# Kernel optimization log

Hardware: AMD Instinct MI355X
Metric: run time of the kernel (lower is better)

The kernel has to match this reference:

```python
"""One hybrid decoder layer: sandwich-RMSNorm + adaLN-conditioned single mixer sub-layer
with two parallel token mixers (NSA sparse attention, sliding-window GQA with sinks),
each widened with a SiLU gate path, projected to D_MODEL, merged by per-channel sigmoid
gates, then one output projection. ALiBi positions everywhere.

Inputs:  x (BATCH, SEQ, D_MODEL) f32, c (BATCH, D_MODEL) f32, per-layer params stacked on a
         leading DEPTH axis.
Output:  (BATCH, SEQ, D_MODEL).
"""
import jax, jax.numpy as jnp
from jax import lax
import numpy as np

D_MODEL = 1024
BATCH = 4
SEQ = 4096
DEPTH = 1

HEAD_DIM = 64
NSA_HEADS = 8
NSA_KV_HEADS = 2
SWA_HEADS = 8
SWA_KV_HEADS = 2
CMP_BLOCK = 32
CMP_STRIDE = 16
CMP_HIDDEN = 256
SLC_BLOCK = 64
N_SELECT = 16
NSA_WINDOW = 512
SWA_WINDOW = 128
Q_BLOCK = 128
RMS_EPS = 1e-6
NEG = -1e30
BIG = 1e30
NSA_WIDTH = NSA_HEADS * HEAD_DIM
SWA_WIDTH = SWA_HEADS * HEAD_DIM
KV_NSA = NSA_KV_HEADS * HEAD_DIM
KV_SWA = SWA_KV_HEADS * HEAD_DIM
SPLIT_SIZES = (NSA_WIDTH, 2 * KV_NSA, 2 * KV_NSA, 2 * KV_NSA, 3 * NSA_HEADS, NSA_WIDTH,
               SWA_WIDTH, 2 * KV_SWA, SWA_WIDTH, 2 * D_MODEL)
D_IN = sum(SPLIT_SIZES)


def split_points():
    pts, acc = [], 0
    for s in SPLIT_SIZES[:-1]:
        acc += s
        pts.append(acc)
    return pts


def alibi_slopes(n, n_kv):
    s = 2.0 ** (-8.0 * (np.arange(n) + 1) / n)
    return jnp.asarray(s, dtype=jnp.float32).reshape(n_kv, n // n_kv)


def rms_norm(x, g):
    xf = x.astype(jnp.float32)
    y = xf * lax.rsqrt(jnp.mean(xf * xf, axis=-1, keepdims=True) + RMS_EPS)
    return (y * g.astype(jnp.float32)).astype(x.dtype)


def q_heads(t, n_kv, r):
    B, S, _ = t.shape
    return t.reshape(B, S, n_kv, r, HEAD_DIM).transpose(0, 2, 3, 1, 4)


def kv_heads(t, n_kv):
    B, S, _ = t.shape
    return t.reshape(B, S, n_kv, HEAD_DIM).transpose(0, 2, 1, 3)


def merge_heads(o):
    B, G, r, S, dh = o.shape
    return o.transpose(0, 3, 1, 2, 4).reshape(B, S, G * r * dh)


def banded_attention(q, k, v, slopes, window, sinks=None):
    """Causal sliding-window GQA over 128-query blocks; keys t-window+1..t; ALiBi; optional sinks."""
    B, G, r, S, dh = q.shape
    nprev = window // Q_BLOCK
    nqb = S // Q_BLOCK
    lk = (nprev + 1) * Q_BLOCK
    pad = nprev * Q_BLOCK
    kp = jnp.pad(k, ((0, 0), (0, 0), (pad, 0), (0, 0)))
    vp = jnp.pad(v, ((0, 0), (0, 0), (pad, 0), (0, 0)))
    idx = jnp.arange(nqb)[:, None] * Q_BLOCK + jnp.arange(lk)[None, :]
    kb = kp[:, :, idx].astype(jnp.float32)
    vb = vp[:, :, idx].astype(jnp.float32)
    qb = q.reshape(B, G, r, nqb, Q_BLOCK, dh).astype(jnp.float32)
    s = jnp.einsum('bgrnqd,bgnkd->bgrnqk', qb, kb) * (dh ** -0.5)
    qpos = jnp.arange(nqb)[:, None] * Q_BLOCK + jnp.arange(Q_BLOCK)[None, :]
    kpos = idx - pad
    dist = qpos[:, :, None] - kpos[:, None, :]
    valid = (dist >= 0) & (dist < window) & (kpos[:, None, :] >= 0)
    s = s - slopes[None, :, :, None, None, None] * dist.astype(jnp.float32)
    s = jnp.where(valid, s, NEG)
    if sinks is not None:
        sink = jnp.broadcast_to(sinks.astype(jnp.float32).reshape(1, G, r, 1, 1, 1), s.shape[:-1] + (1,))
        p = jax.nn.softmax(jnp.concatenate([s, sink], axis=-1), axis=-1)[..., :-1]
    else:
        p = jax.nn.softmax(s, axis=-1)
    o = jnp.einsum('bgrnqk,bgnkd->bgrnqd', p, vb)
    return o.reshape(B, G, r, S, dh).astype(q.dtype)


def compress_blocks(t, pe, w1, w2):
    """NSA compression: overlapping blocks (len CMP_BLOCK, stride CMP_STRIDE) + intra-block
    position embedding, flattened and mapped by an MLP to one token. t (B,G,S,dh) -> (B,G,nc,dh)."""
    B, G, S, dh = t.shape
    nc = (S - CMP_BLOCK) // CMP_STRIDE + 1
    idx = jnp.arange(nc)[:, None] * CMP_STRIDE + jnp.arange(CMP_BLOCK)[None, :]
    blk = t[:, :, idx] + pe
    flat = blk.reshape(B, G, nc, CMP_BLOCK * dh)
    return jax.nn.silu(flat @ w1) @ w2


def compressed_attention(q, kc, vc, slopes):
    """Attention over compressed tokens; block i visible once its last token i*d+l-1 <= t."""
    B, G, r, S, dh = q.shape
    nc = kc.shape[2]
    s = jnp.einsum('bgrqd,bgcd->bgrqc', q.astype(jnp.float32), kc.astype(jnp.float32)) * (dh ** -0.5)
    end = jnp.arange(nc) * CMP_STRIDE + CMP_BLOCK - 1
    dist = jnp.arange(S)[:, None] - end[None, :]
    valid = dist >= 0
    s = s - slopes[None, :, :, None, None] * dist.astype(jnp.float32)
    s = jnp.where(valid, s, NEG)
    p = jax.nn.softmax(s, axis=-1) * jnp.any(valid, axis=-1)[:, None].astype(jnp.float32)
    o = jnp.einsum('bgrqc,bgcd->bgrqd', p, vc.astype(jnp.float32))
    return o.astype(q.dtype), p


def select_blocks(p_cmp):
    """NSA block importance from compressed-attention probs (summed over the GQA group),
    p_slc[j] = sum_{m<l'/d} sum_{n<l/d} p_cmp[(l'/d) j - m - n]; forced initial + 2 local blocks;
    per-query top-n selection. Returns (B,G,S,n_sel) int32 block indices."""
    p = p_cmp.sum(axis=2)
    S, nc = p.shape[2], p.shape[3]
    nsb = S // SLC_BLOCK
    ratio = SLC_BLOCK // CMP_STRIDE
    span = CMP_BLOCK // CMP_STRIDE
    offs = (jnp.arange(ratio)[:, None] + jnp.arange(span)[None, :]).reshape(-1)
    cidx = ratio * jnp.arange(nsb)[:, None] - offs[None, :]
    ok = (cidx >= 0) & (cidx < nc)
    imp = jnp.where(ok, p[..., jnp.clip(cidx, 0, nc - 1)], 0.0).sum(axis=-1)
    cur = jnp.arange(S) // SLC_BLOCK
    j = jnp.arange(nsb)
    causal = j[None, :] <= cur[:, None]
    forced = (j[None, :] == 0) | (j[None, :] == cur[:, None]) | (j[None, :] == cur[:, None] - 1)
    score = jnp.where(causal & forced, BIG, jnp.where(causal, imp, NEG))
    _, idx = lax.top_k(score, min(N_SELECT, nsb))
    return idx


def selected_attention(q, k, v, blk_idx, slopes):
    """Attention over the GATHERED selected blocks of each query, swept over 128-query blocks."""
    B, G, r, S, dh = q.shape
    nsb = S // SLC_BLOCK
    n_sel = blk_idx.shape[-1]
    nqc = S // Q_BLOCK
    kb = k.reshape(B, G, nsb, SLC_BLOCK, dh)
    vb = v.reshape(B, G, nsb, SLC_BLOCK, dh)
    qc = q.reshape(B, G, r, nqc, Q_BLOCK, dh).transpose(3, 0, 1, 2, 4, 5)
    ic = blk_idx.reshape(B, G, nqc, Q_BLOCK, n_sel).transpose(2, 0, 1, 3, 4)
    qpos = jnp.arange(S).reshape(nqc, Q_BLOCK)
    gather = jax.vmap(jax.vmap(lambda blocks, ix: blocks[ix]))

    def one_block(args):
        q_i, ix, qp = args
        k_sel = gather(kb, ix).astype(jnp.float32)
        v_sel = gather(vb, ix).astype(jnp.float32)
        kpos = ix[..., None] * SLC_BLOCK + jnp.arange(SLC_BLOCK)
        dist = (qp[None, None, :, None, None] - kpos)[:, :, None]
        s = jnp.einsum('bgrqd,bgqnkd->bgrqnk', q_i.astype(jnp.float32), k_sel) * (dh ** -0.5)
        s = s - slopes[None, :, :, None, None, None] * dist.astype(jnp.float32)
        s = jnp.where(dist >= 0, s, NEG).reshape(B, G, r, Q_BLOCK, n_sel * SLC_BLOCK)
        p = jax.nn.softmax(s, axis=-1)
        return jnp.einsum('bgrqk,bgqkd->bgrqd', p, v_sel.reshape(B, G, Q_BLOCK, n_sel * SLC_BLOCK, dh))

    o = lax.map(one_block, (qc, ic, qpos))
    return o.transpose(1, 2, 3, 0, 4, 5).reshape(B, G, r, S, dh).astype(q.dtype)


def setup_inputs(seed: int = 0) -> dict:
    key = jax.random.key(seed)
    ks = jax.random.split(key, 20)
    D, L, dh = D_MODEL, DEPTH, HEAD_DIM
    nrm = lambda k, shape, fan: jax.random.normal(k, shape, jnp.float32) * (fan ** -0.5)
    return {
        'x': jax.random.normal(ks[0], (BATCH, SEQ, D), jnp.float32),
        'c': jax.random.normal(ks[1], (BATCH, D), jnp.float32),
        'w_ada': nrm(ks[2], (L, D, 3 * D), D) * 0.5,
        'b_ada': 0.01 * jax.random.normal(ks[3], (L, 3 * D), jnp.float32),
        'g_pre': 1.0 + 0.05 * jax.random.normal(ks[4], (L, D), jnp.float32),
        'g_post': 1.0 + 0.05 * jax.random.normal(ks[5], (L, D), jnp.float32),
        'w_in': nrm(ks[6], (L, D, D_IN), D),
        'pe_cmp_k': 0.02 * jax.random.normal(ks[7], (L, CMP_BLOCK, dh), jnp.float32),
        'pe_cmp_v': 0.02 * jax.random.normal(ks[8], (L, CMP_BLOCK, dh), jnp.float32),
        'w_cmp_k1': nrm(ks[9], (L, CMP_BLOCK * dh, CMP_HIDDEN), CMP_BLOCK * dh),
        'w_cmp_k2': nrm(ks[10], (L, CMP_HIDDEN, dh), CMP_HIDDEN),
        'w_cmp_v1': nrm(ks[11], (L, CMP_BLOCK * dh, CMP_HIDDEN), CMP_BLOCK * dh),
        'w_cmp_v2': nrm(ks[12], (L, CMP_HIDDEN, dh), CMP_HIDDEN),
        'w_o_nsa': nrm(ks[13], (L, NSA_WIDTH, D), NSA_WIDTH),
        'w_o_swa': nrm(ks[14], (L, SWA_WIDTH, D), SWA_WIDTH),
        'w_out': nrm(ks[15], (L, D, D), D),
        'sinks': jax.random.normal(ks[16], (L, SWA_HEADS), jnp.float32),
    }


def reference(x, c, w_ada, b_ada, g_pre, g_post, w_in, pe_cmp_k, pe_cmp_v, w_cmp_k1, w_cmp_k2,
              w_cmp_v1, w_cmp_v2, w_o_nsa, w_o_swa, w_out, sinks):
    B, S, D = x.shape
    ra = NSA_HEADS // NSA_KV_HEADS
    rb = SWA_HEADS // SWA_KV_HEADS
    slopes_a = alibi_slopes(NSA_HEADS, NSA_KV_HEADS)
    slopes_b = alibi_slopes(SWA_HEADS, SWA_KV_HEADS)
    pts = split_points()
    for l in range(DEPTH):
        mod = c @ w_ada[l] + b_ada[l]
        shift, scale, gate = jnp.split(mod, 3, axis=-1)
        h = rms_norm(x, g_pre[l]) * (1.0 + scale[:, None, :]) + shift[:, None, :]
        proj = h @ w_in[l]
        q_a, kv_c, kv_s, kv_w, g_nsa, z_a, q_b, kv_b, z_b, merge = jnp.split(proj, pts, axis=-1)

        qa = q_heads(q_a, NSA_KV_HEADS, ra)
        kc_raw, vc_raw = jnp.split(kv_c, 2, axis=-1)
        ks_, vs_ = jnp.split(kv_s, 2, axis=-1)
        kw_, vw_ = jnp.split(kv_w, 2, axis=-1)
        kc = compress_blocks(kv_heads(kc_raw, NSA_KV_HEADS), pe_cmp_k[l], w_cmp_k1[l], w_cmp_k2[l])
        vc = compress_blocks(kv_heads(vc_raw, NSA_KV_HEADS), pe_cmp_v[l], w_cmp_v1[l], w_cmp_v2[l])
        o_cmp, p_cmp = compressed_attention(qa, kc, vc, slopes_a)
        blk_idx = select_blocks(p_cmp)
        o_slc = selected_attention(qa, kv_heads(ks_, NSA_KV_HEADS), kv_heads(vs_, NSA_KV_HEADS), blk_idx, slopes_a)
        o_win = banded_attention(qa, kv_heads(kw_, NSA_KV_HEADS), kv_heads(vw_, NSA_KV_HEADS), slopes_a, NSA_WINDOW)
        gts = jax.nn.sigmoid(g_nsa.reshape(B, S, 3, NSA_KV_HEADS, ra)).transpose(2, 0, 3, 4, 1)[..., None]
        o_a = gts[0] * o_cmp + gts[1] * o_slc + gts[2] * o_win
        y_a = (merge_heads(o_a) * jax.nn.silu(z_a)) @ w_o_nsa[l]

        qb = q_heads(q_b, SWA_KV_HEADS, rb)
        kb_, vb_ = jnp.split(kv_b, 2, axis=-1)
        o_b = banded_attention(qb, kv_heads(kb_, SWA_KV_HEADS), kv_heads(vb_, SWA_KV_HEADS), slopes_b,
                               SWA_WINDOW, sinks=sinks[l])
        y_b = (merge_heads(o_b) * jax.nn.silu(z_b)) @ w_o_swa[l]

        m_a, m_b = jnp.split(merge, 2, axis=-1)
        y = (jax.nn.sigmoid(m_a) * y_a + jax.nn.sigmoid(m_b) * y_b) @ w_out[l]
        x = x + gate[:, None, :] * rms_norm(y, g_post[l])
    return x
```

## Files before the change

### kernel.hip

```cpp
#include <hip/hip_runtime.h>
#include <hip/hip_cooperative_groups.h>
#include <cstdio>
namespace cg = cooperative_groups;

typedef unsigned short u16;
using bf16x8 = __attribute__((ext_vector_type(8))) short;
using bf16x4 = __attribute__((ext_vector_type(4))) short;
using f32x4 = __attribute__((ext_vector_type(4))) float;
using u32x4 = __attribute__((ext_vector_type(4))) unsigned;
using u32x2 = __attribute__((ext_vector_type(2))) unsigned;
typedef __bf16 bf16x2_t __attribute__((ext_vector_type(2)));
typedef float f32x2_t __attribute__((ext_vector_type(2)));

#define DI __device__ __forceinline__
#define MFMA16(a, b, c) __builtin_amdgcn_mfma_f32_16x16x32_bf16((a), (b), (c), 0, 0, 0)

constexpr int T_TOK = 16384, SEQ = 4096, DM = 1024, LDP = 4352, NIN = 5248;
constexpr float NEGF = -1e30f;
constexpr int C_QA = 0, C_KC = 512, C_ZA = 768, C_QB = 1280, C_ZB = 1792, C_MA = 2304, C_MB = 3328;

constexpr size_t OFF_P = 0;
constexpr size_t OFF_H = OFF_P + (size_t)T_TOK * LDP * 2;
constexpr size_t OFF_U = OFF_H + 33554432;
constexpr size_t OFF_VTS = OFF_U + 33554432;
constexpr size_t OFF_VTW = OFF_VTS + 4194304;
constexpr size_t OFF_VTB = OFF_VTW + 4194304;
constexpr size_t OFF_KS = OFF_VTB + 4194304;
constexpr size_t OFF_KW = OFF_KS + 4194304;
constexpr size_t OFF_KB = OFF_KW + 4194304;
constexpr size_t OFF_WTIN = OFF_KB + 4194304;
constexpr size_t OFF_WTOA = OFF_WTIN + (size_t)NIN * 1024 * 2;
constexpr size_t OFF_WTOB = OFF_WTOA + 1048576;
constexpr size_t OFF_WTOUT = OFF_WTOB + 1048576;
constexpr size_t OFF_WT1K = OFF_WTOUT + 2097152;
constexpr size_t OFF_WT1V = OFF_WT1K + 1048576;
constexpr size_t OFF_WT2K = OFF_WT1V + 1048576;
constexpr size_t OFF_WT2V = OFF_WT2K + 32768;
constexpr size_t OFF_KC = OFF_WT2V + 32768;
constexpr size_t OFF_VCT = OFF_KC + 262144;
constexpr size_t OFF_GN = OFF_VCT + 262144;
constexpr size_t OFF_MOD = OFF_GN + 1048576;
constexpr size_t OFF_BIAS1 = OFF_MOD + 49152;
constexpr size_t OFF_BAR = OFF_BIAS1 + 2048;
constexpr size_t OFF_MODP = OFF_BAR + 256;
constexpr size_t OFF_BIASP = OFF_MODP + 8 * 4 * 3072 * 4;
constexpr size_t WS_NEED = OFF_BIASP + 2 * 32 * 256 * 4;
static_assert(WS_NEED <= 268435456, "workspace layout exceeds 256 MiB");

struct Params {
  const float *x, *c, *w_ada, *b_ada, *g_pre, *g_post, *w_in, *pe_k, *pe_v, *w1k, *w2k, *w1v, *w2v,
      *w_o_nsa, *w_o_swa, *w_out, *sinks;
  float* out;
  char* ws;
};

DI unsigned pack2(float a, float b) {
  f32x2_t v = {a, b};
  bf16x2_t r = __builtin_convertvector(v, bf16x2_t);
  return __builtin_bit_cast(unsigned, r);
}
DI float bf2f(u16 h) { return __uint_as_float(((unsigned)h) << 16); }
DI float bflo(unsigned u) { return __uint_as_float(u << 16); }
DI float bfhi(unsigned u) { return __uint_as_float(u & 0xffff0000u); }
DI float sigmoidf_(float x) { return __builtin_amdgcn_rcpf(1.f + __expf(-x)); }
DI float siluf_(float x) { return x * __builtin_amdgcn_rcpf(1.f + __expf(-x)); }
DI float wave_sum(float v) {
#pragma unroll
  for (int o = 32; o >= 1; o >>= 1) v += __shfl_xor(v, o);
  return v;
}
DI int map_col(int n, int mode) {
  if (mode == 0) return n;
  if (n < 1280) return n;
  if (n < 5120) return n + 24;
  if (n < 5144) return 1280 + (n - 5120);
  return -1;
}
struct TDesc { const float* src; u16* dst; int K, N, kt, nt, mode; };

__device__ void phase0(const Params& p, char* smem) {
  const int half = threadIdx.x >> 8, t = threadIdx.x & 255;
  float* fs = (float*)smem + half * 4352;
  constexpr int N_IN = 16 * 82, N_OA = 8 * 16, N_OUT = 16 * 16, N_1 = 32 * 4, N_2 = 4, N_ADA = 384, N_B = 64;
  constexpr int E0 = N_IN, E1 = E0 + N_OA, E2 = E1 + N_OA, E3 = E2 + N_OUT, E4 = E3 + N_1, E5 = E4 + N_1,
                E6 = E5 + N_2, E7 = E6 + N_2, E8 = E7 + N_ADA, E9 = E8 + N_B;
  const int stride = gridDim.x * 2;
  const int rounds = (E9 + stride - 1) / stride;
  for (int it = 0; it < rounds; ++it) {
    const int item = it * stride + blockIdx.x * 2 + half;
    int kind = 3;
    TDesc d{};
    if (item < E7) {
      kind = 0;
      if (item < E0) d = TDesc{p.w_in, (u16*)(p.ws + OFF_WTIN), 1024, 5144, item / 82, item % 82, 1};
      else if (item < E1) { int i = item - E0; d = TDesc{p.w_o_nsa, (u16*)(p.ws + OFF_WTOA), 512, 1024, i / 16, i % 16, 0}; }
      else if (item < E2) { int i = item - E1; d = TDesc{p.w_o_swa, (u16*)(p.ws + OFF_WTOB), 512, 1024, i / 16, i % 16, 0}; }
      else if (item < E3) { int i = item - E2; d = TDesc{p.w_out, (u16*)(p.ws + OFF_WTOUT), 1024, 1024, i / 16, i % 16, 0}; }
      else if (item < E4) { int i = item - E3; d = TDesc{p.w1k, (u16*)(p.ws + OFF_WT1K), 2048, 256, i / 4, i % 4, 0}; }
      else if (item < E5) { int i = item - E4; d = TDesc{p.w1v, (u16*)(p.ws + OFF_WT1V), 2048, 256, i / 4, i % 4, 0}; }
      else if (item < E6) { int i = item - E5; d = TDesc{p.w2k, (u16*)(p.ws + OFF_WT2K), 256, 64, i, 0, 0}; }
      else { int i = item - E6; d = TDesc{p.w2v, (u16*)(p.ws + OFF_WT2V), 256, 64, i, 0, 0}; }
    } else if (item < E8) kind = 1;
    else if (item < E9) kind = 2;

    if (kind == 0) {
      const int tx = t & 63, ty = t >> 6;
      const int k0 = d.kt * 64, n0 = d.nt * 64;
      const int sc = map_col(n0 + tx, d.mode);
#pragma unroll
      for (int i = 0; i < 16; ++i) {
        int k = ty + 4 * i;
        fs[k * 65 + tx] = (sc >= 0) ? d.src[(size_t)(k0 + k) * d.N + sc] : 0.f;
      }
    } else if (kind == 1) {
      const int ai = item - E7, q = ai / 48;
      int n0 = (ai % 48) * 64, col = t & 63, kg = t >> 6;
      float a0 = 0.f, a1 = 0.f, a2 = 0.f, a3 = 0.f;
#pragma unroll 8
      for (int i = 0; i < 32; ++i) {
        const int k = q * 128 + kg + 4 * i;
        float w = p.w_ada[(size_t)k * 3072 + n0 + col];
        a0 += p.c[k] * w; a1 += p.c[1024 + k] * w; a2 += p.c[2048 + k] * w; a3 += p.c[3072 + k] * w;
      }
      fs[(kg * 4 + 0) * 64 + col] = a0; fs[(kg * 4 + 1) * 64 + col] = a1;
      fs[(kg * 4 + 2) * 64 + col] = a2; fs[(kg * 4 + 3) * 64 + col] = a3;
    }
    __syncthreads();
    if (kind == 0) {
      const int k0 = d.kt * 64, n0 = d.nt * 64;
      const int c2 = t & 31, r = t >> 5;
#pragma unroll
      for (int i = 0; i < 8; ++i) {
        int rr = r + 8 * i;
        unsigned v = pack2(fs[(2 * c2) * 65 + rr], fs[(2 * c2 + 1) * 65 + rr]);
        *(unsigned*)(d.dst + (size_t)(n0 + rr) * d.K + k0 + 2 * c2) = v;
      }
    } else if (kind == 1) {
      const int ai = item - E7, q = ai / 48;
      int n0 = (ai % 48) * 64, col = t & 63, b = t >> 6;
      float s = fs[(0 * 4 + b) * 64 + col] + fs[(1 * 4 + b) * 64 + col] + fs[(2 * 4 + b) * 64 + col] +
                fs[(3 * 4 + b) * 64 + col];
      ((float*)(p.ws + OFF_MODP))[(q * 4 + b) * 3072 + n0 + col] = s;
    } else if (kind == 2) {
      const int bi = item - E8, kv = bi >> 5, kc = bi & 31;
      const float* pe = (kv ? p.pe_v : p.pe_k) + kc * 64;
      const float* w1 = (kv ? p.w1v : p.w1k) + (size_t)kc * 64 * 256;
      float a = 0.f;
#pragma unroll 16
      for (int k = 0; k < 64; ++k) a += pe[k] * w1[(size_t)k * 256 + t];
      ((float*)(p.ws + OFF_BIASP))[(kv * 32 + kc) * 256 + t] = a;
    }
    __syncthreads();
  }
}

DI float mod_value(const Params& p, int b, int idx) {
  const float* mp = (const float*)(p.ws + OFF_MODP) + b * 3072 + idx;
  float s = p.b_ada[idx];
#pragma unroll
  for (int q = 0; q < 8; ++q) s += mp[q * 4 * 3072];
  return s;
}
__device__ void phase1(const Params& p, char* smem) {
  const int t = threadIdx.x, lane = t & 63, wave = t >> 6;
  float* gs = (float*)smem;
  float* sh = gs + 1024;
  u16* H = (u16*)(p.ws + OFF_H);
  for (int row0 = blockIdx.x * 64; row0 < T_TOK; row0 += gridDim.x * 64) {
    const int b = row0 >> 12;
    __syncthreads();
    for (int c = t; c < 1024; c += 512) {
      sh[c] = mod_value(p, b, c);
      gs[c] = p.g_pre[c] * (1.f + mod_value(p, b, 1024 + c));
    }
    __syncthreads();
#pragma unroll 2
    for (int rr = 0; rr < 8; ++rr) {
      const int row = row0 + wave * 8 + rr;
      const float4* xr = (const float4*)(p.x + (size_t)row * 1024);
      float4 v[4];
      float ss = 0.f;
#pragma unroll
      for (int i = 0; i < 4; ++i) {
        v[i] = xr[lane + 64 * i];
        ss += v[i].x * v[i].x + v[i].y * v[i].y + v[i].z * v[i].z + v[i].w * v[i].w;
      }
      ss = wave_sum(ss);
      const float rstd = rsqrtf(ss * (1.f / 1024.f) + 1e-6f);
#pragma unroll
      for (int i = 0; i < 4; ++i) {
        const int cidx = lane + 64 * i;
        float4 g = ((const float4*)gs)[cidx];
        float4 s4 = ((const float4*)sh)[cidx];
        float h0 = v[i].x * rstd * g.x + s4.x;
        float h1 = v[i].y * rstd * g.y + s4.y;
        float h2 = v[i].z * rstd * g.z + s4.z;
        float h3 = v[i].w * rstd * g.w + s4.w;
        u32x2 o = {pack2(h0, h1), pack2(h2, h3)};
        *(u32x2*)(H + (size_t)row * 1024 + cidx * 4) = o;
      }
    }
  }
}
constexpr int G_STAGE = 32768;
constexpr int SMEM_BYTES = 139264;

DI void glds16(const void* g, char* lds_wave_base) {
  __builtin_amdgcn_global_load_lds((const unsigned*)g, (unsigned*)lds_wave_base, 16, 0, 0);
}
DI int swz_g(int x) { return (0x78 >> (2 * x)) & 3; }

DI void zero_acc84(f32x4 (&acc)[8][4]) {
#pragma unroll
  for (int i = 0; i < 8; ++i)
#pragma unroll
    for (int j = 0; j < 4; ++j) acc[i][j] = (f32x4){0.f, 0.f, 0.f, 0.f};
}
DI void zero_acc(f32x4 (&acc)[4][4]) {
#pragma unroll
  for (int i = 0; i < 4; ++i)
#pragma unroll
    for (int j = 0; j < 4; ++j) acc[i][j] = (f32x4){0.f, 0.f, 0.f, 0.f};
}

template <bool HASMID, class Geom, class Mid, class Epi>
DI void gemm_stream(const Geom& geom, const Mid& mid, const Epi& epi, char* smem) {
  constexpr int NK = 32;
  const int t = threadIdx.x, lane = t & 63, wave = __builtin_amdgcn_readfirstlane(t >> 6);
  const int wm = wave >> 2, wn = wave & 3, quad = lane >> 4, l15 = lane & 15;
  const int total = geom.count() * NK;
  const int lr = lane >> 2;
  const int lc = ((lane & 3) ^ swz_g((lane >> 4) & 3)) * 8;

  auto issue = [&](int g, int stg) {
    const int tile = geom.tile_of(g >> 5), kt = g & (NK - 1);
    const u16 *a, *b;
    int lda, ldb;
    geom.ptrs(tile, kt, a, lda, b, ldb);
    char* st = smem + stg * G_STAGE + wave * 4096;
    const u16* src = (wave < 4) ? a + (size_t)(wave * 64 + lr) * lda + lc : b + (size_t)((wave - 4) * 64 + lr) * ldb + lc;
    const int ld = (wave < 4) ? lda : ldb;
#pragma unroll
    for (int i = 0; i < 4; ++i) glds16(src + (size_t)(i * 16) * ld, st + i * 1024);
  };

  __syncthreads();
  if (total > 0) { issue(0, 0); issue(1, 1); issue(2, 2); }
  f32x4 acc[8][4];
  zero_acc84(acc);
  const int rpos = (quad ^ swz_g(l15 >> 2)) * 16;
  const int aoff = (wm * 128 + l15) * 64 + rpos;
  const int boff = 16384 + (wn * 64 + l15) * 64 + rpos;
  int sidx = 0, g = 0;
  auto step = [&]() {
    if (g + 2 < total) asm volatile("s_waitcnt vmcnt(8)" ::: "memory");
    else if (g + 1 < total) asm volatile("s_waitcnt vmcnt(4)" ::: "memory");
    else asm volatile("s_waitcnt vmcnt(0)" ::: "memory");
    asm volatile("s_waitcnt lgkmcnt(0)" ::: "memory");
    __builtin_amdgcn_s_barrier();
    if (g + 3 < total) issue(g + 3, (sidx + 3) & 3);
    const char* st = smem + sidx * G_STAGE;
    bf16x8 bfr[4], af[8];
#pragma unroll
    for (int j = 0; j < 4; ++j) bfr[j] = *(const bf16x8*)(st + boff + j * 1024);
#pragma unroll
    for (int i = 0; i < 8; ++i) af[i] = *(const bf16x8*)(st + aoff + i * 1024);
#pragma unroll
    for (int i = 0; i < 8; ++i)
#pragma unroll
      for (int j = 0; j < 4; ++j) acc[i][j] = MFMA16(bfr[j], af[i], acc[i][j]);
    sidx = (sidx + 1) & 3;
    ++g;
  };
  const int ntile = geom.count();
  for (int tj = 0; tj < ntile; ++tj) {
    const int tile = geom.tile_of(tj);
    for (int kt = 0; kt < NK / 2; ++kt) step();
    if (HASMID) mid(tile, acc);
    for (int kt = NK / 2; kt < NK; ++kt) step();
    epi(tile, acc);
    zero_acc84(acc);
  }
  __syncthreads();
}

struct Geom2 {
  const u16 *H, *W;
  DI int count() const {
    if (gridDim.x != 256) return ((int)blockIdx.x < 1280) ? (1279 - (int)blockIdx.x) / (int)gridDim.x + 1 : 0;
    return 5;
  }
  DI int tile_of(int j) const {
    if (gridDim.x != 256) return blockIdx.x + j * gridDim.x;
    const int x = blockIdx.x & 7, s = blockIdx.x >> 3;
    return (8 * x + (s & 7)) * 20 + 4 * j + (s >> 3);
  }
  DI void ptrs(int tile, int kt, const u16*& a, int& lda, const u16*& b, int& ldb) const {
    const int m0 = (tile / 20) * 256, n0 = (tile % 20) * 256;
    a = H + (size_t)m0 * 1024 + kt * 32; lda = 1024;
    b = W + (size_t)n0 * 1024 + kt * 32; ldb = 1024;
  }
};

__device__ void phase2(const Params& p, char* smem) {
  Geom2 geom{(const u16*)(p.ws + OFF_H), (const u16*)(p.ws + OFF_WTIN)};
  u16* P = (u16*)(p.ws + OFF_P);
  char* ws = p.ws;
  const int t = threadIdx.x, lane = t & 63, wave = t >> 6, wm = wave >> 2, wn = wave & 3, quad_ = lane >> 4,
            l15_ = lane & 15;
  auto epi = [&](int tile, f32x4 (&acc)[8][4]) {
    int l15 = l15_, quad = quad_;
    asm volatile("" : "+v"(l15), "+v"(quad));
    const int m0 = (tile / 20) * 256, n0 = (tile % 20) * 256;
    const int nc0 = n0 + wn * 64, cg = nc0 >> 6;
    const bool vgrp = (cg == 14) || (cg == 15) || (cg == 18) || (cg == 19) || (cg == 38) || (cg == 39);
    if (vgrp) {
      u16* VT = (u16*)(ws + (cg < 16 ? OFF_VTS : (cg < 20 ? OFF_VTW : OFF_VTB)));
      const int grp = cg & 1;
      const int b = m0 >> 12;
#pragma unroll
      for (int i = 0; i < 8; ++i)
#pragma unroll
        for (int j = 0; j < 4; ++j) {
          const int tok = m0 + wm * 128 + i * 16 + l15;
          const int s = tok & 4095;
          const int d = j * 16 + quad * 4;
          u16* dst = VT + (size_t)(b * 2 + grp) * (64 * 4096) + (size_t)(s >> 5) * 2048 + d * 32 + (s & 31);
          unsigned p01 = pack2(acc[i][j][0], acc[i][j][1]), p23 = pack2(acc[i][j][2], acc[i][j][3]);
          dst[0] = (u16)(p01 & 0xffffu);
          dst[32] = (u16)(p01 >> 16);
          dst[64] = (u16)(p23 & 0xffffu);
          dst[96] = (u16)(p23 >> 16);
        }
    } else {
      int mode;
      u16* dstb;
      int dld;
      const int bgrow = (m0 >> 12) * 2;
      if (cg < 8) { mode = 1; dstb = P + C_QA + cg * 64; dld = LDP; }
      else if (cg < 12) { mode = 0; dstb = P + C_KC + (cg - 8) * 64; dld = LDP; }
      else if (cg < 20) {
        mode = 0;
        dstb = (u16*)(ws + (cg < 16 ? OFF_KS : OFF_KW)) + (size_t)(bgrow + (cg & 1)) * 4096 * 64 - (size_t)(m0 & ~4095) * 64;
        dld = 64;
      }
      else if (cg < 28) { mode = 2; dstb = P + C_ZA + (cg - 20) * 64; dld = LDP; }
      else if (cg < 36) { mode = 1; dstb = P + C_QB + (cg - 28) * 64; dld = LDP; }
      else if (cg < 40) {
        mode = 0;
        dstb = (u16*)(ws + OFF_KB) + (size_t)(bgrow + (cg & 1)) * 4096 * 64 - (size_t)(m0 & ~4095) * 64;
        dld = 64;
      }
      else if (cg < 48) { mode = 2; dstb = P + C_ZB + (cg - 40) * 64; dld = LDP; }
      else { mode = 3; dstb = P + C_MA + (cg - 48) * 64; dld = LDP; }
      const bool lin_one = (mode == 3), use_sig = (mode >= 2);
      const float mul = (mode == 1) ? 0.125f * 1.44269504f : 1.f;
#pragma unroll
      for (int i = 0; i < 8; ++i)
#pragma unroll
        for (int j = 0; j < 4; ++j) {
          const int tok = m0 + wm * 128 + i * 16 + l15;
          const int n = j * 16 + quad * 4;
          const float a0 = acc[i][j][0], a1 = acc[i][j][1], a2 = acc[i][j][2], a3 = acc[i][j][3];
          const float s0 = sigmoidf_(a0), s1 = sigmoidf_(a1), s2 = sigmoidf_(a2), s3 = sigmoidf_(a3);
          const float v0 = (lin_one ? 1.f : a0 * mul) * (use_sig ? s0 : 1.f);
          const float v1 = (lin_one ? 1.f : a1 * mul) * (use_sig ? s1 : 1.f);
          const float v2 = (lin_one ? 1.f : a2 * mul) * (use_sig ? s2 : 1.f);
          const float v3 = (lin_one ? 1.f : a3 * mul) * (use_sig ? s3 : 1.f);
          u32x2 o = {pack2(v0, v1), pack2(v2, v3)};
          *(u32x2*)(dstb + (size_t)tok * dld + n) = o;
        }
    }
  };
  auto nomid = [](int, f32x4 (&)[8][4]) {};
  gemm_stream<false>(geom, nomid, epi, smem);

  const int l15 = l15_, quad = quad_;
  {
    const u16* H = geom.H;
    const u16* Wg = geom.W + (size_t)5120 * 1024;
    u16* GN = (u16*)(ws + OFF_GN);
    const int nwv = gridDim.x * 8;
    for (int it = blockIdx.x * 8 + wave; it < 1024; it += nwv) {
      const int tok0 = it * 16;
      f32x4 c0 = (f32x4){0.f, 0.f, 0.f, 0.f}, c1 = c0;
      const u16* hp = H + (size_t)(tok0 + l15) * 1024 + quad * 8;
      const u16* wp = Wg + (size_t)l15 * 1024 + quad * 8;
#pragma unroll 8
      for (int ks = 0; ks < 32; ++ks) {
        bf16x8 hf = *(const bf16x8*)(hp + ks * 32);
        bf16x8 w0 = *(const bf16x8*)(wp + ks * 32);
        bf16x8 w1 = *(const bf16x8*)(wp + 16 * 1024 + ks * 32);
        c0 = MFMA16(w0, hf, c0);
        c1 = MFMA16(w1, hf, c1);
      }
      u32x2 o0 = {pack2(sigmoidf_(c0[0]), sigmoidf_(c0[1])), pack2(sigmoidf_(c0[2]), sigmoidf_(c0[3]))};
      u32x2 o1 = {pack2(sigmoidf_(c1[0]), sigmoidf_(c1[1])), pack2(sigmoidf_(c1[2]), sigmoidf_(c1[3]))};
      *(u32x2*)(GN + (size_t)(tok0 + l15) * 32 + quad * 4) = o0;
      *(u32x2*)(GN + (size_t)(tok0 + l15) * 32 + 16 + quad * 4) = o1;
    }
  }
}

__device__ void phase3(const Params& p, char* smem) {
  const u16* P = (const u16*)(p.ws + OFF_P);
  const float* bias1 = (const float*)(p.ws + OFF_BIASP);
  const int t = threadIdx.x, lane = t & 63, wave = t >> 6, quad = lane >> 4, l15 = lane & 15;
  u16* hs = (u16*)smem;
  for (int item = blockIdx.x; item < 256; item += gridDim.x) {
    const int kv = item >> 7, bg = (item >> 4) & 7, ct = item & 15;
    const int b = bg >> 1, g = bg & 1, c0 = ct * 16;
    const u16* Wt1 = (const u16*)(p.ws + (kv ? OFF_WT1V : OFF_WT1K));
    const u16* Wt2 = (const u16*)(p.ws + (kv ? OFF_WT2V : OFF_WT2K));
    const int col0 = C_KC + kv * 128 + g * 64;
    const int crow = c0 + l15;
    f32x4 acc[2];
    acc[0] = (f32x4){0.f, 0.f, 0.f, 0.f};
    acc[1] = acc[0];
    const u16* wb = Wt1 + (size_t)(wave * 32 + l15) * 2048 + quad * 8;
#pragma unroll 8
    for (int ks = 0; ks < 64; ++ks) {
      int tokl = 16 * crow + (ks >> 1);
      tokl = tokl > 4095 ? 4095 : tokl;
      bf16x8 af = *(const bf16x8*)(P + (size_t)(b * 4096 + tokl) * LDP + col0 + (ks & 1) * 32 + quad * 8);
#pragma unroll
      for (int j = 0; j < 2; ++j) {
        bf16x8 bfr = *(const bf16x8*)(wb + (size_t)(j * 16) * 2048 + ks * 32);
        acc[j] = MFMA16(af, bfr, acc[j]);
      }
    }
    __syncthreads();
#pragma unroll
    for (int j = 0; j < 2; ++j) {
      const int n = wave * 32 + j * 16 + l15;
      float bb = 0.f;
#pragma unroll 8
      for (int kc = 0; kc < 32; ++kc) bb += bias1[(kv * 32 + kc) * 256 + n];
#pragma unroll
      for (int r = 0; r < 4; ++r) {
        float hval = siluf_(acc[j][r] + bb);
        hs[(quad * 4 + r) * 264 + n] = (u16)(pack2(hval, 0.f) & 0xffffu);
      }
    }
    __syncthreads();
    if (wave < 4) {
      f32x4 o = (f32x4){0.f, 0.f, 0.f, 0.f};
#pragma unroll
      for (int ks = 0; ks < 8; ++ks) {
        bf16x8 hf = *(const bf16x8*)(hs + l15 * 264 + ks * 32 + quad * 8);
        bf16x8 wf = *(const bf16x8*)(Wt2 + (size_t)(wave * 16 + l15) * 256 + ks * 32 + quad * 8);
        if (kv == 0) o = MFMA16(wf, hf, o);
        else o = MFMA16(hf, wf, o);
      }
      if (kv == 0) {
        u16* KC = (u16*)(p.ws + OFF_KC);
        const int c = c0 + l15;
        u32x2 ov = {pack2(o[0], o[1]), pack2(o[2], o[3])};
        if (c == 255) ov = (u32x2){0u, 0u};
        *(u32x2*)(KC + (size_t)(bg * 256 + c) * 64 + wave * 16 + quad * 4) = ov;
      } else {
        u16* VCT = (u16*)(p.ws + OFF_VCT);
        const int cb = c0 + quad * 4;
        float o3 = (cb + 3 == 255) ? 0.f : o[3];
        u32x2 ov = {pack2(o[0], o[1]), pack2(o[2], o3)};
        *(u32x2*)(VCT + (size_t)(bg * 64 + wave * 16 + l15) * 256 + cb) = ov;
      }
    }
  }
}

struct QF {
  const char* base;
  DI bf16x8 get(int nt, int kk) const {
    int off = (nt * 2 + kk) * 1024;
    asm volatile("" : "+v"(off));
    return *(const bf16x8*)(base + off);
  }
};

DI void load_q(QF& qf, char* qslot, const u16* P, int tokbase, int qcol, int lane) {
  const u16* q = P + (size_t)(tokbase + (lane & 15)) * LDP + qcol + (lane >> 4) * 8;
  char* dst = qslot + lane * 16;
#pragma unroll
  for (int nt = 0; nt < 4; ++nt) {
    *(bf16x8*)(dst + (nt * 2 + 0) * 1024) = *(const bf16x8*)(q + nt * 64);
    *(bf16x8*)(dst + (nt * 2 + 1) * 1024) = *(const bf16x8*)(q + nt * 64 + 32);
  }
  qf.base = dst;
}

DI void qk_step(const QF& qf, const u16* kptr, size_t kstride, int lane, f32x4 (&s)[2][4]) {
#pragma unroll
  for (int kt2 = 0; kt2 < 2; ++kt2) {
    const u16* kp = kptr + (size_t)(kt2 * 16 + (lane & 15)) * kstride + (lane >> 4) * 8;
    bf16x8 k0 = *(const bf16x8*)(kp), k1 = *(const bf16x8*)(kp + 32);
#pragma unroll
    for (int nt = 0; nt < 4; ++nt) {
      f32x4 z = (f32x4){0.f, 0.f, 0.f, 0.f};
      z = MFMA16(k0, qf.get(nt, 0), z);
      s[kt2][nt] = MFMA16(k1, qf.get(nt, 1), z);
    }
  }
}

DI void pv_step(const bf16x8 (&pf)[4], const u16* vtptr, size_t vtstride, int lane, f32x4 (&o)[4][4]) {
#pragma unroll
  for (int dt = 0; dt < 4; ++dt) {
    const u16* vp = vtptr + (size_t)(dt * 16 + (lane & 15)) * vtstride + (lane >> 4) * 4;
    bf16x4 lo = *(const bf16x4*)vp, hi = *(const bf16x4*)(vp + 16);
    bf16x8 vf = __builtin_shufflevector(lo, hi, 0, 1, 2, 3, 4, 5, 6, 7);
#pragma unroll
    for (int nt = 0; nt < 4; ++nt) o[dt][nt] = MFMA16(vf, pf[nt], o[dt][nt]);
  }
}

DI bf16x8 pack8(const float (&pv)[8]) {
  unsigned a = pack2(pv[0], pv[1]), b = pack2(pv[2], pv[3]), c = pack2(pv[4], pv[5]), d = pack2(pv[6], pv[7]);
  u32x4 u = {a, b, c, d};
  return __builtin_bit_cast(bf16x8, u);
}

DI float ex2(float x) { return __builtin_amdgcn_exp2f(x); }

struct KV { bf16x8 kf[2][2]; const u16* vp; };
DI void load_kv(KV& kv, const u16* kptr, size_t kstride, const u16* vtptr, size_t vtstride, int lane) {
#pragma unroll
  for (int kt2 = 0; kt2 < 2; ++kt2) {
    const u16* kp = kptr + (size_t)(kt2 * 16 + (lane & 15)) * kstride + (lane >> 4) * 8;
    kv.kf[kt2][0] = *(const bf16x8*)(kp);
    kv.kf[kt2][1] = *(const bf16x8*)(kp + 32);
  }
  kv.vp = vtptr + (size_t)(lane & 15) * vtstride + (lane >> 4) * 4;
}

template <class MaskF>
DI void attn_compute(const QF& qf, const KV& kv, size_t vtstride, const float (&slope)[4], float (&m)[4],
                     float (&l)[4], f32x4 (&o)[4][4], bool allvalid, MaskF maskf) {
  bf16x8 vf[4];
#pragma unroll
  for (int dt = 0; dt < 4; ++dt) {
    const u16* vp = kv.vp + (size_t)(dt * 16) * vtstride;
    bf16x4 lo = *(const bf16x4*)vp, hi = *(const bf16x4*)(vp + 16);
    vf[dt] = __builtin_shufflevector(lo, hi, 0, 1, 2, 3, 4, 5, 6, 7);
  }
  float fd[8];
  bool valid[8];
#pragma unroll
  for (int kt2 = 0; kt2 < 2; ++kt2)
#pragma unroll
    for (int r = 0; r < 4; ++r) maskf(kt2, r, fd[kt2 * 4 + r], valid[kt2 * 4 + r]);
  bf16x8 pf[4];
#pragma unroll
  for (int nt = 0; nt < 4; ++nt) {
    f32x4 s0 = (f32x4){0.f, 0.f, 0.f, 0.f}, s1 = s0;
    const bf16x8 q0 = qf.get(nt, 0), q1 = qf.get(nt, 1);
    s0 = MFMA16(kv.kf[0][0], q0, s0);
    s0 = MFMA16(kv.kf[0][1], q1, s0);
    s1 = MFMA16(kv.kf[1][0], q0, s1);
    s1 = MFMA16(kv.kf[1][1], q1, s1);
    float sv[8];
    float mx = NEGF;
    if (allvalid) {
#pragma unroll
      for (int r = 0; r < 4; ++r) {
        sv[r] = s0[r] - slope[nt] * fd[r];
        sv[4 + r] = s1[r] - slope[nt] * fd[4 + r];
        mx = fmaxf(mx, fmaxf(sv[r], sv[4 + r]));
      }
    } else {
#pragma unroll
      for (int r = 0; r < 4; ++r) {
        sv[r] = valid[r] ? s0[r] - slope[nt] * fd[r] : NEGF;
        sv[4 + r] = valid[4 + r] ? s1[r] - slope[nt] * fd[4 + r] : NEGF;
        mx = fmaxf(mx, fmaxf(sv[r], sv[4 + r]));
      }
    }
    if (__any(mx > m[nt] + 8.f)) {
      mx = fmaxf(mx, __shfl_xor(mx, 16));
      mx = fmaxf(mx, __shfl_xor(mx, 32));
      const float mnew = fmaxf(m[nt], mx);
      const float alpha = ex2(m[nt] - mnew);
      m[nt] = mnew;
      l[nt] *= alpha;
#pragma unroll
      for (int dt = 0; dt < 4; ++dt) o[dt][nt] *= alpha;
    }
    float pv[8];
    float ps = 0.f;
    if (allvalid) {
#pragma unroll
      for (int i = 0; i < 8; ++i) {
        pv[i] = ex2(sv[i] - m[nt]);
        ps += pv[i];
      }
    } else {
#pragma unroll
      for (int i = 0; i < 8; ++i) {
        pv[i] = valid[i] ? ex2(sv[i] - m[nt]) : 0.f;
        ps += pv[i];
      }
    }
    l[nt] += ps;
    pf[nt] = pack8(pv);
  }
#pragma unroll
  for (int dt = 0; dt < 4; ++dt)
#pragma unroll
    for (int nt = 0; nt < 4; ++nt) o[dt][nt] = MFMA16(vf[dt], pf[nt], o[dt][nt]);
}

template <class NextF, class LoadF, class CompF>
DI void attn_pipeline(NextF next, LoadF load, CompF comp) {
  int k0 = next();
  if (k0 < 0) return;
  KV cur;
  load(cur, k0);
  while (true) {
    const int k1 = next();
    KV nxt = cur;
    if (k1 >= 0) load(nxt, k1);
    comp(cur, k0);
    if (k1 < 0) break;
    cur = nxt;
    k0 = k1;
  }
}

DI void softmax_step(f32x4 (&s)[2][4], float (&m)[4], float (&l)[4], f32x4 (&o)[4][4], bf16x8 (&pf)[4]) {
#pragma unroll
  for (int nt = 0; nt < 4; ++nt) {
    float mx = NEGF;
#pragma unroll
    for (int kt2 = 0; kt2 < 2; ++kt2)
#pragma unroll
      for (int r = 0; r < 4; ++r) mx = fmaxf(mx, s[kt2][nt][r]);
    mx = fmaxf(mx, __shfl_xor(mx, 16));
    mx = fmaxf(mx, __shfl_xor(mx, 32));
    const float mnew = fmaxf(m[nt], mx);
    const float alpha = __expf(m[nt] - mnew);
    m[nt] = mnew;
    float pv[8];
    float ps = 0.f;
#pragma unroll
    for (int kt2 = 0; kt2 < 2; ++kt2)
#pragma unroll
      for (int r = 0; r < 4; ++r) {
        float sv = s[kt2][nt][r];
        float e = (sv > -5e29f) ? __expf(sv - mnew) : 0.f;
        pv[kt2 * 4 + r] = e;
        ps += e;
      }
    l[nt] = l[nt] * alpha + ps;
#pragma unroll
    for (int dt = 0; dt < 4; ++dt) o[dt][nt] *= alpha;
    pf[nt] = pack8(pv);
  }
}

DI void init_state(float (&m)[4], float (&l)[4], f32x4 (&o)[4][4]) {
#pragma unroll
  for (int nt = 0; nt < 4; ++nt) { m[nt] = NEGF; l[nt] = 0.f; }
  zero_acc(o);
}
DI float quad_sum(float v) { v += __shfl_xor(v, 16); v += __shfl_xor(v, 32); return v; }

DI void accum_gated(f32x4 (&tot)[4][4], const f32x4 (&o)[4][4], const float (&l)[4], const float (&gate)[4]) {
#pragma unroll
  for (int nt = 0; nt < 4; ++nt) {
    float lt = quad_sum(l[nt]);
    float sc = lt > 0.f ? gate[nt] / lt : 0.f;
#pragma unroll
    for (int dt = 0; dt < 4; ++dt) tot[dt][nt] += o[dt][nt] * sc;
  }
}

template <int W>
DI void banded_attn(const QF& qf, const u16* kbase, int t0, const u16* vt, int lane,
                    const float (&slope)[4], float (&m)[4], float (&l)[4], f32x4 (&o)[4][4]) {
  const int tok = t0 + (lane & 15), quad = lane >> 4;
  int kstart = t0 - (W - 1);
  kstart = kstart < 0 ? 0 : (kstart & ~31);
  int knext = kstart;
  attn_pipeline(
      [&]() { int k = knext; knext += 32; return (k <= t0 + 15) ? k : -1; },
      [&](KV& kv, int key0) { load_kv(kv, kbase + (size_t)key0 * 64, 64, vt + (size_t)key0 * 64, 32, lane); },
      [&](const KV& kv, int key0) {
        attn_compute(qf, kv, 32, slope, m, l, o, (key0 + 31 <= t0) && (key0 >= t0 + 15 - (W - 1)),
                     [&](int kt2, int r, float& fd, bool& valid) {
                       const int dist = tok - (key0 + kt2 * 16 + quad * 4 + r);
                       valid = (dist >= 0) && (dist < W);
                       fd = (float)dist;
                     });
      });
}
DI void tot_store(float* TOT, size_t grow, int g, int quad, const f32x4 (&o)[4][4], const float (&sc)[4], bool add) {
#pragma unroll
  for (int nt = 0; nt < 4; ++nt)
#pragma unroll
    for (int dt = 0; dt < 4; ++dt) {
      f32x4* ptr = (f32x4*)(TOT + grow * 512 + (g * 4 + nt) * 64 + dt * 16 + quad * 4);
      f32x4 v = o[dt][nt] * sc[nt];
      if (add) v += *ptr;
      *ptr = v;
    }
}

__device__ void nsa_item(const Params& p, int item, char* smem) {
  const u16* P = (const u16*)(p.ws + OFF_P);
  const u16* GN = (const u16*)(p.ws + OFF_GN);
  float* TOT = (float*)(p.ws + OFF_U);
  const int t = threadIdx.x, lane = t & 63, wave = t >> 6, quad = lane >> 4, l15 = lane & 15;
  const int bg = item >> 5, tb0 = (item & 31) * 128;
  const int b = bg >> 1, g = bg & 1;
  const int t0 = tb0 + wave * 16, tok = t0 + l15;
  const size_t grow = (size_t)(b * 4096 + tok);
  QF qf;
  load_q(qf, smem + 66560 + wave * 8192, P, b * 4096 + t0, C_QA + g * 256, lane);
  float slope[4];
#pragma unroll
  for (int nt = 0; nt < 4; ++nt) slope[nt] = exp2f(-(float)(g * 4 + nt + 1)) * 1.44269504f;
  float m[4], l[4];
  f32x4 o[4][4];
  float gate[4];

  const u16* KC = (const u16*)(p.ws + OFF_KC) + (size_t)bg * 256 * 64;
  const u16* VCT = (const u16*)(p.ws + OFF_VCT) + (size_t)bg * 64 * 256;
  const int ncv = (tb0 + 127 >= 31) ? (((tb0 + 127 - 31) >> 4) + 1) : 0;
  const int steps = (ncv + 31) >> 5;
#pragma unroll
  for (int nt = 0; nt < 4; ++nt) { m[nt] = NEGF; l[nt] = 0.f; }
  for (int st = 0; st < steps; ++st) {
    f32x4 s[2][4];
    qk_step(qf, KC + (size_t)(st * 32) * 64, 64, lane, s);
#pragma unroll
    for (int nt = 0; nt < 4; ++nt) {
      float mx = NEGF;
#pragma unroll
      for (int kt2 = 0; kt2 < 2; ++kt2)
#pragma unroll
        for (int r = 0; r < 4; ++r) {
          const int c = st * 32 + kt2 * 16 + quad * 4 + r;
          const int dist = tok - (16 * c + 31);
          float sv = (dist >= 0) ? s[kt2][nt][r] - slope[nt] * (float)dist : NEGF;
          s[kt2][nt][r] = sv;
          mx = fmaxf(mx, sv);
        }
      mx = fmaxf(mx, __shfl_xor(mx, 16));
      mx = fmaxf(mx, __shfl_xor(mx, 32));
      const float mnew = fmaxf(m[nt], mx);
      float ps = 0.f;
#pragma unroll
      for (int kt2 = 0; kt2 < 2; ++kt2)
#pragma unroll
        for (int r = 0; r < 4; ++r) {
          float sv = s[kt2][nt][r];
          ps += (sv > -5e29f) ? ex2(sv - mnew) : 0.f;
        }
      l[nt] = l[nt] * ex2(m[nt] - mnew) + ps;
      m[nt] = mnew;
    }
  }
  float invl[4];
#pragma unroll
  for (int nt = 0; nt < 4; ++nt) {
    float lt = quad_sum(l[nt]);
    invl[nt] = lt > 0.f ? 1.f / lt : 0.f;
  }
  float2* xy = (float2*)smem + wave * (16 * 65);
  __syncthreads();
  for (int j = steps * 8 + quad; j < 64; j += 4) xy[l15 * 65 + j] = (float2){0.f, 0.f};
  zero_acc(o);
  for (int st = 0; st < steps; ++st) {
    bf16x8 kf[2][2];
#pragma unroll
    for (int kt2 = 0; kt2 < 2; ++kt2) {
      const u16* kp = KC + (size_t)(st * 32 + kt2 * 16 + l15) * 64 + quad * 8;
      kf[kt2][0] = *(const bf16x8*)(kp);
      kf[kt2][1] = *(const bf16x8*)(kp + 32);
    }
    bf16x8 pf[4];
    float psum[8];
#pragma unroll
    for (int i = 0; i < 8; ++i) psum[i] = 0.f;
#pragma unroll
    for (int nt = 0; nt < 4; ++nt) {
      f32x4 s0 = (f32x4){0.f, 0.f, 0.f, 0.f}, s1 = s0;
      const bf16x8 q0 = qf.get(nt, 0), q1 = qf.get(nt, 1);
      s0 = MFMA16(kf[0][0], q0, s0);
      s0 = MFMA16(kf[0][1], q1, s0);
      s1 = MFMA16(kf[1][0], q0, s1);
      s1 = MFMA16(kf[1][1], q1, s1);
      float pv[8];
#pragma unroll
      for (int kt2 = 0; kt2 < 2; ++kt2)
#pragma unroll
        for (int r = 0; r < 4; ++r) {
          const int c = st * 32 + kt2 * 16 + quad * 4 + r;
          const int dist = tok - (16 * c + 31);
          float sv = (kt2 ? s1[r] : s0[r]) - slope[nt] * (float)dist;
          float e = (dist >= 0) ? ex2(sv - m[nt]) * invl[nt] : 0.f;
          pv[kt2 * 4 + r] = e;
          psum[kt2 * 4 + r] += e;
        }
      pf[nt] = pack8(pv);
    }
#pragma unroll
    for (int kt2 = 0; kt2 < 2; ++kt2) {
      float X = psum[kt2 * 4], Y = X + 2.f * (psum[kt2 * 4 + 1] + psum[kt2 * 4 + 2] + psum[kt2 * 4 + 3]);
      xy[l15 * 65 + (st * 2 + kt2) * 4 + quad] = (float2){X, Y};
    }
    pv_step(pf, VCT + st * 32, 256, lane, o);
  }
#pragma unroll
  for (int nt = 0; nt < 4; ++nt) gate[nt] = bf2f(GN[grow * 32 + 0 * 8 + g * 4 + nt]);
  tot_store(TOT, grow, g, quad, o, gate, false);
  __syncthreads();
  unsigned mlo = 0u, mhi = 0u;
  if (lane < 16) {
    const int tp = t0 + lane, cur = tp >> 6;
    float* sc = (float*)(xy + lane * 65);
    float prevY = 0.f;
    for (int jb = 0; jb < 64; ++jb) {
      float2 v = xy[lane * 65 + jb];
      float imp = v.x + prevY;
      prevY = v.y;
      const bool causal = jb <= cur;
      const bool forced = (jb == 0) | (jb == cur) | (jb == cur - 1);
      sc[jb] = causal ? (forced ? 1e30f : imp) : -1e30f;
    }
    for (int it = 0; it < 16; ++it) {
      float best = -3.0e38f;
      int bi = 0;
      for (int jb = 0; jb < 64; ++jb) {
        float v = sc[jb];
        if (v > best) { best = v; bi = jb; }
      }
      sc[bi] = -3.4e38f;
      if (bi <= cur) {
        if (bi < 32) mlo |= 1u << bi; else mhi |= 1u << (bi - 32);
      }
    }
  }
  mlo = __shfl(mlo, l15);
  mhi = __shfl(mhi, l15);

  {
    init_state(m, l, o);
    const u16* vt = (const u16*)(p.ws + OFF_VTS) + (size_t)bg * 64 * 4096;
    unsigned ulo = mlo, uhi = mhi;
#pragma unroll
    for (int sh = 1; sh < 16; sh <<= 1) { ulo |= __shfl_xor(ulo, sh); uhi |= __shfl_xor(uhi, sh); }
    ulo = __builtin_amdgcn_readfirstlane(ulo);
    uhi = __builtin_amdgcn_readfirstlane(uhi);
    unsigned long long um = ((unsigned long long)uhi << 32) | ulo;
    int pend = -1;
    const u16* kbase = (const u16*)(p.ws + OFF_KS) + (size_t)bg * 4096 * 64;
    attn_pipeline(
        [&]() {
          if (pend >= 0) { int k = pend; pend = -1; return k; }
          if (um == 0ull) return -1;
          const int jb = __builtin_ctzll(um);
          um &= um - 1ull;
          const int k = jb * 64;
          if (k + 32 <= t0 + 15) pend = k + 32;
          return k;
        },
        [&](KV& kv, int key0) { load_kv(kv, kbase + (size_t)key0 * 64, 64, vt + (size_t)key0 * 64, 32, lane); },
        [&](const KV& kv, int key0) {
          const int jb = key0 >> 6;
          const bool mine = (jb < 32) ? ((mlo >> jb) & 1u) : ((mhi >> (jb - 32)) & 1u);
          attn_compute(qf, kv, 32, slope, m, l, o, __all(mine) && (key0 + 31 <= t0),
                       [&](int kt2, int r, float& fd, bool& valid) {
                         const int dist = tok - (key0 + kt2 * 16 + quad * 4 + r);
                         valid = mine && (dist >= 0);
                         fd = (float)dist;
                       });
        });
    float scl[4];
#pragma unroll
    for (int nt = 0; nt < 4; ++nt) {
      float lt = quad_sum(l[nt]);
      scl[nt] = lt > 0.f ? bf2f(GN[grow * 32 + 1 * 8 + g * 4 + nt]) / lt : 0.f;
    }
    tot_store(TOT, grow, g, quad, o, scl, true);
  }
  {
    init_state(m, l, o);
    const u16* vt = (const u16*)(p.ws + OFF_VTW) + (size_t)bg * 64 * 4096;
    banded_attn<512>(qf, (const u16*)(p.ws + OFF_KW) + (size_t)bg * 4096 * 64, t0, vt, lane, slope, m, l, o);
    u16* OA = (u16*)(p.ws + OFF_H);
#pragma unroll
    for (int nt = 0; nt < 4; ++nt) {
      float lt = quad_sum(l[nt]);
      const float scw = lt > 0.f ? bf2f(GN[grow * 32 + 2 * 8 + g * 4 + nt]) / lt : 0.f;
#pragma unroll
      for (int dt = 0; dt < 4; ++dt) {
        const int col = (g * 4 + nt) * 64 + dt * 16 + quad * 4;
        f32x4 tv = *(const f32x4*)(TOT + grow * 512 + col) + o[dt][nt] * scw;
        u32x2 z = *(const u32x2*)(P + grow * LDP + C_ZA + col);
        u32x2 ov = {pack2(tv[0] * bflo(z.x), tv[1] * bfhi(z.x)), pack2(tv[2] * bflo(z.y), tv[3] * bfhi(z.y))};
        *(u32x2*)(OA + grow * 512 + col) = ov;
      }
    }
  }
}

__device__ void swa_item(const Params& p, int item, char* smem) {
  const u16* P = (const u16*)(p.ws + OFF_P);
  const int t = threadIdx.x, lane = t & 63, wave = t >> 6, quad = lane >> 4, l15 = lane & 15;
  const int bg = item >> 5, tb0 = (item & 31) * 128;
  const int b = bg >> 1, g = bg & 1;
  const int t0 = tb0 + wave * 16, tok = t0 + l15;
  const size_t grow = (size_t)(b * 4096 + tok);
  QF qf;
  load_q(qf, smem + 66560 + wave * 8192, P, b * 4096 + t0, C_QB + g * 256, lane);
  float slope[4];
#pragma unroll
  for (int nt = 0; nt < 4; ++nt) slope[nt] = exp2f(-(float)(g * 4 + nt + 1)) * 1.44269504f;
  float m[4], l[4];
  f32x4 o[4][4];
  init_state(m, l, o);
  const u16* vt = (const u16*)(p.ws + OFF_VTB) + (size_t)bg * 64 * 4096;
  banded_attn<128>(qf, (const u16*)(p.ws + OFF_KB) + (size_t)bg * 4096 * 64, t0, vt, lane, slope, m, l, o);
  u16* OB = (u16*)(p.ws + OFF_H) + (size_t)T_TOK * 512;
#pragma unroll
  for (int nt = 0; nt < 4; ++nt) {
    float lt = quad_sum(l[nt]) + ex2(p.sinks[g * 4 + nt] * 1.44269504f - m[nt]);
    float inv = 1.f / lt;
#pragma unroll
    for (int dt = 0; dt < 4; ++dt) {
      const int col = (g * 4 + nt) * 64 + dt * 16 + quad * 4;
      u32x2 z = *(const u32x2*)(P + grow * LDP + C_ZB + col);
      u32x2 ov = {pack2(o[dt][nt][0] * inv * bflo(z.x), o[dt][nt][1] * inv * bfhi(z.x)),
                  pack2(o[dt][nt][2] * inv * bflo(z.y), o[dt][nt][3] * inv * bfhi(z.y))};
      *(u32x2*)(OB + grow * 512 + col) = ov;
    }
  }
}

__device__ void phase4(const Params& p, char* smem) {
  for (int item = blockIdx.x; item < 512; item += gridDim.x) {
    if (item < 256) nsa_item(p, 255 - item, smem);
    else swa_item(p, item - 256, smem);
  }
}

DI int tiles5_count() {
  if (gridDim.x != 256) return ((int)blockIdx.x < 256) ? (255 - (int)blockIdx.x) / (int)gridDim.x + 1 : 0;
  return 1;
}
DI int tiles5_of(int j) {
  if (gridDim.x != 256) return blockIdx.x + j * gridDim.x;
  const int x = blockIdx.x & 7, s = blockIdx.x >> 3;
  return (8 * x + (s & 7)) * 4 + (s >> 3);
}
struct Geom5a {
  const u16 *OA, *OB, *WA, *WB;
  DI int count() const { return tiles5_count(); }
  DI int tile_of(int j) const { return tiles5_of(j); }
  DI void ptrs(int tile, int kt, const u16*& a, int& lda, const u16*& b, int& ldb) const {
    const int m0 = (tile >> 2) * 256, n0 = (tile & 3) * 256;
    lda = 512; ldb = 512;
    if (kt < 16) { a = OA + (size_t)m0 * 512 + kt * 32; b = WA + (size_t)n0 * 512 + kt * 32; }
    else { a = OB + (size_t)m0 * 512 + (kt - 16) * 32; b = WB + (size_t)n0 * 512 + (kt - 16) * 32; }
  }
};
__device__ void phase5a(const Params& p, char* smem) {
  const u16* OA = (const u16*)(p.ws + OFF_H);
  Geom5a geom{OA, OA + (size_t)T_TOK * 512, (const u16*)(p.ws + OFF_WTOA), (const u16*)(p.ws + OFF_WTOB)};
  const u16* P = (const u16*)(p.ws + OFF_P);
  u16* U = (u16*)(p.ws + OFF_U);
  const int t = threadIdx.x, lane = t & 63, wave = t >> 6, wm = wave >> 2, wn = wave & 3, quad_ = lane >> 4,
            l15_ = lane & 15;
  auto mid = [&](int tile, f32x4 (&acc)[8][4]) {
    int l15 = l15_, quad = quad_;
    asm volatile("" : "+v"(l15), "+v"(quad));
    const int m0 = (tile >> 2) * 256, n0 = (tile & 3) * 256;
#pragma unroll
    for (int i = 0; i < 8; ++i)
#pragma unroll
      for (int j = 0; j < 4; ++j) {
        const int tok = m0 + wm * 128 + i * 16 + l15;
        const int n = n0 + wn * 64 + j * 16 + quad * 4;
        u32x2 ga = *(const u32x2*)(P + (size_t)tok * LDP + C_MA + n);
        u32x2 gb = *(const u32x2*)(P + (size_t)tok * LDP + C_MB + n);
        acc[i][j][0] *= bflo(ga.x) * __builtin_amdgcn_rcpf(bflo(gb.x));
        acc[i][j][1] *= bfhi(ga.x) * __builtin_amdgcn_rcpf(bfhi(gb.x));
        acc[i][j][2] *= bflo(ga.y) * __builtin_amdgcn_rcpf(bflo(gb.y));
        acc[i][j][3] *= bfhi(ga.y) * __builtin_amdgcn_rcpf(bfhi(gb.y));
        if (j == 3) __builtin_amdgcn_sched_barrier(0);
      }
  };
  auto epi = [&](int tile, f32x4 (&acc)[8][4]) {
    int l15 = l15_, quad = quad_;
    asm volatile("" : "+v"(l15), "+v"(quad));
    const int m0 = (tile >> 2) * 256, n0 = (tile & 3) * 256;
#pragma unroll
    for (int i = 0; i < 8; ++i)
#pragma unroll
      for (int j = 0; j < 4; ++j) {
        const int tok = m0 + wm * 128 + i * 16 + l15;
        const int n = n0 + wn * 64 + j * 16 + quad * 4;
        u32x2 gb = *(const u32x2*)(P + (size_t)tok * LDP + C_MB + n);
        u32x2 ov = {pack2(acc[i][j][0] * bflo(gb.x), acc[i][j][1] * bfhi(gb.x)),
                    pack2(acc[i][j][2] * bflo(gb.y), acc[i][j][3] * bfhi(gb.y))};
        *(u32x2*)(U + (size_t)tok * 1024 + n) = ov;
        if (j == 3) __builtin_amdgcn_sched_barrier(0);
      }
  };
  gemm_stream<true>(geom, mid, epi, smem);
}

struct Geom5b {
  const u16 *U, *W;
  DI int count() const { return tiles5_count(); }
  DI int tile_of(int j) const { return tiles5_of(j); }
  DI void ptrs(int tile, int kt, const u16*& a, int& lda, const u16*& b, int& ldb) const {
    const int m0 = (tile >> 2) * 256, n0 = (tile & 3) * 256;
    lda = 1024; ldb = 1024;
    a = U + (size_t)m0 * 1024 + kt * 32;
    b = W + (size_t)n0 * 1024 + kt * 32;
  }
};
__device__ void phase5b(const Params& p, char* smem) {
  Geom5b geom{(const u16*)(p.ws + OFF_U), (const u16*)(p.ws + OFF_WTOUT)};
  u16* Y = (u16*)(p.ws + OFF_P);
  const int t = threadIdx.x, lane = t & 63, wave = t >> 6, wm = wave >> 2, wn = wave & 3, quad_ = lane >> 4,
            l15_ = lane & 15;
  auto epi = [&](int tile, f32x4 (&acc)[8][4]) {
    int l15 = l15_, quad = quad_;
    asm volatile("" : "+v"(l15), "+v"(quad));
    const int m0 = (tile >> 2) * 256, n0 = (tile & 3) * 256;
#pragma unroll
    for (int i = 0; i < 8; ++i)
#pragma unroll
      for (int j = 0; j < 4; ++j) {
        const int tok = m0 + wm * 128 + i * 16 + l15;
        const int n = n0 + wn * 64 + j * 16 + quad * 4;
        u32x2 ov = {pack2(acc[i][j][0], acc[i][j][1]), pack2(acc[i][j][2], acc[i][j][3])};
        *(u32x2*)(Y + (size_t)tok * 1024 + n) = ov;
      }
  };
  auto nomid = [](int, f32x4 (&)[8][4]) {};
  gemm_stream<false>(geom, nomid, epi, smem);
}

__device__ void phase5c(const Params& p, char* smem) {
  const int t = threadIdx.x, lane = t & 63, wave = t >> 6;
  float* gg = (float*)smem;
  const u16* Y = (const u16*)(p.ws + OFF_P);
  for (int row0 = blockIdx.x * 64; row0 < T_TOK; row0 += gridDim.x * 64) {
    const int b = row0 >> 12;
    __syncthreads();
    for (int c = t; c < 1024; c += 512) gg[c] = p.g_post[c] * mod_value(p, b, 2048 + c);
    __syncthreads();
#pragma unroll 2
    for (int rr = 0; rr < 8; ++rr) {
      const int row = row0 + wave * 8 + rr;
      const u32x4* yr = (const u32x4*)(Y + (size_t)row * 1024);
      const float4* xr = (const float4*)(p.x + (size_t)row * 1024);
      float v[16];
      float ss = 0.f;
#pragma unroll
      for (int i = 0; i < 2; ++i) {
        u32x4 u = yr[lane + 64 * i];
        v[i * 8 + 0] = bflo(u.x); v[i * 8 + 1] = bfhi(u.x); v[i * 8 + 2] = bflo(u.y); v[i * 8 + 3] = bfhi(u.y);
        v[i * 8 + 4] = bflo(u.z); v[i * 8 + 5] = bfhi(u.z); v[i * 8 + 6] = bflo(u.w); v[i * 8 + 7] = bfhi(u.w);
      }
#pragma unroll
      for (int i = 0; i < 16; ++i) ss += v[i] * v[i];
      ss = wave_sum(ss);
      const float rstd = rsqrtf(ss * (1.f / 1024.f) + 1e-6f);
#pragma unroll
      for (int i = 0; i < 2; ++i)
#pragma unroll
        for (int hh = 0; hh < 2; ++hh) {
          const int c4 = (lane + 64 * i) * 2 + hh;
          float4 g = ((const float4*)gg)[c4];
          float4 xv = xr[c4];
          float4 o;
          o.x = xv.x + g.x * (v[i * 8 + hh * 4 + 0] * rstd);
          o.y = xv.y + g.y * (v[i * 8 + hh * 4 + 1] * rstd);
          o.z = xv.z + g.z * (v[i * 8 + hh * 4 + 2] * rstd);
          o.w = xv.w + g.w * (v[i * 8 + hh * 4 + 3] * rstd);
          ((float4*)(p.out + (size_t)row * 1024))[c4] = o;
        }
    }
  }
}
DI void grid_barrier(unsigned* counter, unsigned target) {
  asm volatile("s_waitcnt vmcnt(0) lgkmcnt(0)" ::: "memory");
  __syncthreads();
  if (threadIdx.x == 0) {
    __threadfence();
    asm volatile("s_waitcnt vmcnt(0)" ::: "memory");
    __hip_atomic_fetch_add(counter, 1u, __ATOMIC_RELAXED, __HIP_MEMORY_SCOPE_AGENT);
    while (__hip_atomic_load(counter, __ATOMIC_RELAXED, __HIP_MEMORY_SCOPE_AGENT) < target) __builtin_amdgcn_s_sleep(2);
    __threadfence();
  }
  __syncthreads();
}

extern __shared__ __attribute__((aligned(16))) char smem[];
__global__ void __launch_bounds__(512) mk(Params p) {
  cg::grid_group grid = cg::this_grid();
  unsigned* bar = (unsigned*)(p.ws + OFF_BAR);
  const unsigned nb = gridDim.x;
  phase0(p, smem);
  grid.sync();
  phase1(p, smem);
  grid_barrier(bar, nb);
  phase2(p, smem);
  grid_barrier(bar, 2 * nb);
  phase3(p, smem);
  grid_barrier(bar, 3 * nb);
  phase4(p, smem);
  grid_barrier(bar, 4 * nb);
  phase5a(p, smem);
  grid_barrier(bar, 5 * nb);
  phase5b(p, smem);
  grid_barrier(bar, 6 * nb);
  phase5c(p, smem);
}

extern "C" void kernel_launch(void* const* d_in, const int* in_sizes, int n_in, void* d_out, int out_size,
                              void* d_ws, size_t ws_size, hipStream_t stream) {
  static int grid_blocks = 0;
  if (!grid_blocks) {
    int dev = 0, cus = 0, per_cu = 0;
    (void)hipGetDevice(&dev);
    (void)hipDeviceGetAttribute(&cus, hipDeviceAttributeMultiprocessorCount, dev);
    (void)hipFuncSetAttribute((const void*)mk, hipFuncAttributeMaxDynamicSharedMemorySize, SMEM_BYTES);
    (void)hipOccupancyMaxActiveBlocksPerMultiprocessor(&per_cu, mk, 512, SMEM_BYTES);
    if (per_cu > 1) per_cu = 1;
    if (per_cu < 1) per_cu = 1;
    grid_blocks = cus * per_cu;
  }
  if (ws_size < WS_NEED) fprintf(stderr, "workspace too small: %zu < %zu\n", ws_size, (size_t)WS_NEED);
  Params p{};
  const float* const* in = (const float* const*)d_in;
  p.x = in[0]; p.c = in[1]; p.w_ada = in[2]; p.b_ada = in[3]; p.g_pre = in[4]; p.g_post = in[5]; p.w_in = in[6];
  p.pe_k = in[7]; p.pe_v = in[8]; p.w1k = in[9]; p.w2k = in[10]; p.w1v = in[11]; p.w2v = in[12];
  p.w_o_nsa = in[13]; p.w_o_swa = in[14]; p.w_out = in[15]; p.sinks = in[16];
  p.out = (float*)d_out;
  p.ws = (char*)d_ws;
  (void)hipMemsetAsync((char*)d_ws + OFF_BAR, 0, 256, stream);
  void* args[] = {&p};
  hipError_t e = hipLaunchCooperativeKernel((void*)mk, dim3(grid_blocks), dim3(512), args, SMEM_BYTES, stream);
  if (e != hipSuccess) fprintf(stderr, "cooperative launch failed: %s (grid %d)\n", hipGetErrorString(e), grid_blocks);
}
```

Measured before the change: 845.1 us.

## Replace streaming GEMM with ping-pong 256x256 BK64 pipeline and restructure phases

```diff
diff --git a/kernel.hip b/kernel.hip
--- a/kernel.hip
+++ b/kernel.hip
@@ -15,9 +15,9 @@
 #define DI __device__ __forceinline__
 #define MFMA16(a, b, c) __builtin_amdgcn_mfma_f32_16x16x32_bf16((a), (b), (c), 0, 0, 0)
 
-constexpr int T_TOK = 16384, SEQ = 4096, DM = 1024, LDP = 4352, NIN = 5248;
+constexpr int T_TOK = 16384, SEQ = 4096, DM = 1024, LDP = 4160, NIN = 5248;
 constexpr float NEGF = -1e30f;
-constexpr int C_QA = 0, C_KC = 512, C_ZA = 768, C_QB = 1280, C_ZB = 1792, C_MA = 2304, C_MB = 3328;
+constexpr int C_QA = 0, C_ZA = 512, C_QB = 1024, C_ZB = 1536, C_MA = 2048, C_MB = 3072;
 
 constexpr size_t OFF_P = 0;
 constexpr size_t OFF_H = OFF_P + (size_t)T_TOK * LDP * 2;
@@ -28,7 +28,8 @@
 constexpr size_t OFF_KS = OFF_VTB + 4194304;
 constexpr size_t OFF_KW = OFF_KS + 4194304;
 constexpr size_t OFF_KB = OFF_KW + 4194304;
-constexpr size_t OFF_WTIN = OFF_KB + 4194304;
+constexpr size_t OFF_KCR = OFF_KB + 4194304;
+constexpr size_t OFF_WTIN = OFF_KCR + 8388608;
 constexpr size_t OFF_WTOA = OFF_WTIN + (size_t)NIN * 1024 * 2;
 constexpr size_t OFF_WTOB = OFF_WTOA + 1048576;
 constexpr size_t OFF_WTOUT = OFF_WTOB + 1048576;
@@ -78,6 +79,7 @@
 }
 struct TDesc { const float* src; u16* dst; int K, N, kt, nt, mode; };
 
+template <int PART>
 __device__ void phase0(const Params& p, char* smem) {
   const int half = threadIdx.x >> 8, t = threadIdx.x & 255;
   float* fs = (float*)smem + half * 4352;
@@ -85,12 +87,14 @@
   constexpr int E0 = N_IN, E1 = E0 + N_OA, E2 = E1 + N_OA, E3 = E2 + N_OUT, E4 = E3 + N_1, E5 = E4 + N_1,
                 E6 = E5 + N_2, E7 = E6 + N_2, E8 = E7 + N_ADA, E9 = E8 + N_B;
   const int stride = gridDim.x * 2;
-  const int rounds = (E9 + stride - 1) / stride;
+  constexpr int LO = (PART == 0) ? E7 : 0, HI = (PART == 0) ? E9 : E7;
+  const int rounds = (HI - LO + stride - 1) / stride;
+  __syncthreads();
   for (int it = 0; it < rounds; ++it) {
-    const int item = it * stride + blockIdx.x * 2 + half;
+    const int item = LO + it * stride + blockIdx.x * 2 + half;
     int kind = 3;
     TDesc d{};
-    if (item < E7) {
+    if (PART == 1 && item < E7) {
       kind = 0;
       if (item < E0) d = TDesc{p.w_in, (u16*)(p.ws + OFF_WTIN), 1024, 5144, item / 82, item % 82, 1};
       else if (item < E1) { int i = item - E0; d = TDesc{p.w_o_nsa, (u16*)(p.ws + OFF_WTOA), 512, 1024, i / 16, i % 16, 0}; }
@@ -100,8 +104,8 @@
       else if (item < E5) { int i = item - E4; d = TDesc{p.w1v, (u16*)(p.ws + OFF_WT1V), 2048, 256, i / 4, i % 4, 0}; }
       else if (item < E6) { int i = item - E5; d = TDesc{p.w2k, (u16*)(p.ws + OFF_WT2K), 256, 64, i, 0, 0}; }
       else { int i = item - E6; d = TDesc{p.w2v, (u16*)(p.ws + OFF_WT2V), 256, 64, i, 0, 0}; }
-    } else if (item < E8) kind = 1;
-    else if (item < E9) kind = 2;
+    } else if (PART == 0 && item < E8) kind = 1;
+    else if (PART == 0 && item < E9) kind = 2;
 
     if (kind == 0) {
       const int tx = t & 63, ty = t >> 6;
@@ -202,180 +206,216 @@
     }
   }
 }
-constexpr int G_STAGE = 32768;
 constexpr int SMEM_BYTES = 139264;
-
-DI void glds16(const void* g, char* lds_wave_base) {
-  __builtin_amdgcn_global_load_lds((const unsigned*)g, (unsigned*)lds_wave_base, 16, 0, 0);
-}
-DI int swz_g(int x) { return (0x78 >> (2 * x)) & 3; }
-
-DI void zero_acc84(f32x4 (&acc)[8][4]) {
-#pragma unroll
-  for (int i = 0; i < 8; ++i)
+DI void zero_acc(f32x4 (&acc)[4][4]) {
+#pragma unroll
+  for (int i = 0; i < 4; ++i)
 #pragma unroll
     for (int j = 0; j < 4; ++j) acc[i][j] = (f32x4){0.f, 0.f, 0.f, 0.f};
 }
-DI void zero_acc(f32x4 (&acc)[4][4]) {
-#pragma unroll
-  for (int i = 0; i < 4; ++i)
-#pragma unroll
-    for (int j = 0; j < 4; ++j) acc[i][j] = (f32x4){0.f, 0.f, 0.f, 0.f};
-}
-
-template <bool HASMID, class Geom, class Mid, class Epi>
-DI void gemm_stream(const Geom& geom, const Mid& mid, const Epi& epi, char* smem) {
-  constexpr int NK = 32;
-  const int t = threadIdx.x, lane = t & 63, wave = __builtin_amdgcn_readfirstlane(t >> 6);
-  const int wm = wave >> 2, wn = wave & 3, quad = lane >> 4, l15 = lane & 15;
-  const int total = geom.count() * NK;
-  const int lr = lane >> 2;
-  const int lc = ((lane & 3) ^ swz_g((lane >> 4) & 3)) * 8;
-
-  auto issue = [&](int g, int stg) {
-    const int tile = geom.tile_of(g >> 5), kt = g & (NK - 1);
-    const u16 *a, *b;
-    int lda, ldb;
-    geom.ptrs(tile, kt, a, lda, b, ldb);
-    char* st = smem + stg * G_STAGE + wave * 4096;
-    const u16* src = (wave < 4) ? a + (size_t)(wave * 64 + lr) * lda + lc : b + (size_t)((wave - 4) * 64 + lr) * ldb + lc;
-    const int ld = (wave < 4) ? lda : ldb;
-#pragma unroll
-    for (int i = 0; i < 4; ++i) glds16(src + (size_t)(i * 16) * ld, st + i * 1024);
-  };
-
-  __syncthreads();
-  if (total > 0) { issue(0, 0); issue(1, 1); issue(2, 2); }
-  f32x4 acc[8][4];
-  zero_acc84(acc);
-  const int rpos = (quad ^ swz_g(l15 >> 2)) * 16;
-  const int aoff = (wm * 128 + l15) * 64 + rpos;
-  const int boff = 16384 + (wn * 64 + l15) * 64 + rpos;
-  int sidx = 0, g = 0;
-  auto step = [&]() {
-    if (g + 2 < total) asm volatile("s_waitcnt vmcnt(8)" ::: "memory");
-    else if (g + 1 < total) asm volatile("s_waitcnt vmcnt(4)" ::: "memory");
-    else asm volatile("s_waitcnt vmcnt(0)" ::: "memory");
-    asm volatile("s_waitcnt lgkmcnt(0)" ::: "memory");
-    __builtin_amdgcn_s_barrier();
-    if (g + 3 < total) issue(g + 3, (sidx + 3) & 3);
-    const char* st = smem + sidx * G_STAGE;
-    bf16x8 bfr[4], af[8];
-#pragma unroll
-    for (int j = 0; j < 4; ++j) bfr[j] = *(const bf16x8*)(st + boff + j * 1024);
-#pragma unroll
-    for (int i = 0; i < 8; ++i) af[i] = *(const bf16x8*)(st + aoff + i * 1024);
-#pragma unroll
-    for (int i = 0; i < 8; ++i)
-#pragma unroll
-      for (int j = 0; j < 4; ++j) acc[i][j] = MFMA16(bfr[j], af[i], acc[i][j]);
-    sidx = (sidx + 1) & 3;
-    ++g;
-  };
-  const int ntile = geom.count();
-  for (int tj = 0; tj < ntile; ++tj) {
-    const int tile = geom.tile_of(tj);
-    for (int kt = 0; kt < NK / 2; ++kt) step();
-    if (HASMID) mid(tile, acc);
-    for (int kt = NK / 2; kt < NK; ++kt) step();
-    epi(tile, acc);
-    zero_acc84(acc);
-  }
-  __syncthreads();
-}
-
-struct Geom2 {
-  const u16 *H, *W;
-  DI int count() const {
-    if (gridDim.x != 256) return ((int)blockIdx.x < 1280) ? (1279 - (int)blockIdx.x) / (int)gridDim.x + 1 : 0;
-    return 5;
-  }
-  DI int tile_of(int j) const {
-    if (gridDim.x != 256) return blockIdx.x + j * gridDim.x;
-    const int x = blockIdx.x & 7, s = blockIdx.x >> 3;
-    return (8 * x + (s & 7)) * 20 + 4 * j + (s >> 3);
-  }
-  DI void ptrs(int tile, int kt, const u16*& a, int& lda, const u16*& b, int& ldb) const {
-    const int m0 = (tile / 20) * 256, n0 = (tile % 20) * 256;
-    a = H + (size_t)m0 * 1024 + kt * 32; lda = 1024;
-    b = W + (size_t)n0 * 1024 + kt * 32; ldb = 1024;
+namespace pg8 {
+#define PG8_LAS __attribute__((address_space(3)))
+constexpr int BM = 256, BK = 64, HALF = 128, HTB = HALF * BK * 2, NXCD = 8, WGM = 8;
+DI int lds_byte(int r, int c) { const int st = (r >> 4) * 2 + (c >> 5), rr = r & 15, cc = c & 31, ob = rr * 64 + cc * 2; return st * 1024 + (ob ^ (((ob >> 9) & 1) << 5)); }
+DI void stage_rc(int b, int& R, int& C) { const int st = b / 1024, sb = b % 1024, swz = sb ^ (((sb >> 9) & 1) << 5); R = (st >> 1) * 16 + swz / 64; C = (st & 1) * 32 + (swz % 64) / 2; }
+struct Unit { int pm, pn; };
+struct Gemm { const u16* A; const u16* Bt; const u16* A2; const u16* Bt2; int M, N, K; };
+struct StaticOrder {
+  int nM, nN, nwg, G, c;
+  DI void init(int M, int N, int G_, int c_) { nM = M / BM; nN = N / BM; nwg = nM * nN; G = G_; c = c_; }
+  DI bool next(int i, Unit& u) const {
+    const long L = (long)i * G + c; if (L >= nwg) return false;
+    int wgid = (int)L; { const int q = nwg / NXCD, r = nwg % NXCD, xcd = wgid % NXCD, off = wgid / NXCD; wgid = (xcd < r ? xcd * (q + 1) : r * (q + 1) + (xcd - r) * q) + off; }
+    const int nig = WGM * nN, gid = wgid / nig, fm = gid * WGM, gsz = (nM - fm) < WGM ? (nM - fm) : WGM;
+    u.pm = fm + ((wgid % nig) % gsz); u.pn = (wgid % nig) / gsz; return true;
   }
 };
 
+template <class Epi>
+DI void gemm_phase(PG8_LAS unsigned char* lds, const Gemm g, const StaticOrder& S, const Epi& E) {
+  const int tid = threadIdx.x, wid = __builtin_amdgcn_readfirstlane(tid >> 6), lane = tid & 63, wr = wid >> 2, wc = wid & 3, fr = lane & 15, fq = lane >> 4;
+  const int K = g.K, ntH = K / BK, nt = g.A2 ? 2 * ntH : ntH;
+  unsigned voffA[2], voffB[2];
+#pragma unroll
+  for (int i = 0; i < 2; ++i) { int R, C; stage_rc(tid * 16 + i * 8192, R, C); voffA[i] = (unsigned)(R * K + C) * 2u; voffB[i] = voffA[i]; }
+  const size_t kstep = (size_t)(BK * 2);
+  const size_t hstep = (size_t)HALF * K * 2;
+  const size_t tstep = 2 * hstep;
+  const unsigned ldsw = (unsigned)wid * 1024u;
+  const int aoff = lds_byte(wr * 64 + fr, fq * 8), boff = lds_byte(wc * 32 + fr, fq * 8);
+#define PG8_SA(b, h) (((b) * 2 + (h)) * HTB)
+#define PG8_SB(b, h) ((4 + (b) * 2 + (h)) * HTB)
+#define PG8_STAGE(bufoff, gbase, voff) do { _Pragma("unroll") for (int _i = 0; _i < 2; ++_i) \
+    __builtin_amdgcn_global_load_lds((const unsigned*)((const char*)(gbase) + (voff)[_i]), (PG8_LAS unsigned*)(lds + (bufoff) + ldsw + _i * 8192), 16, 0, 0); } while (0)
+#define PG8_LDA(dst, b, h) do { _Pragma("unroll") for (int m = 0; m < 4; ++m) _Pragma("unroll") for (int k = 0; k < 2; ++k) dst[m][k] = *(const PG8_LAS bf16x8*)(lds + PG8_SA(b, h) + aoff + m * 2048 + k * 1024); } while (0)
+#define PG8_LDB(dst, b, h) do { _Pragma("unroll") for (int n = 0; n < 2; ++n) _Pragma("unroll") for (int k = 0; k < 2; ++k) dst[n][k] = *(const PG8_LAS bf16x8*)(lds + PG8_SB(b, h) + boff + n * 2048 + k * 1024); } while (0)
+#define PG8_MMA(ai, bj, At, Bt) do { __builtin_amdgcn_s_setprio(1); _Pragma("unroll") for (int m = 0; m < 4; ++m) _Pragma("unroll") for (int n = 0; n < 2; ++n) _Pragma("unroll") for (int k = 0; k < 2; ++k) \
+    acc[ai][bj][m][n] = __builtin_amdgcn_mfma_f32_16x16x32_bf16(Bt[n][k], At[m][k], acc[ai][bj][m][n], 0, 0, 0); __builtin_amdgcn_s_setprio(0); } while (0)
+#define PG8_WAIT_V(n) asm volatile("s_waitcnt vmcnt(" #n ")" ::: "memory")
+#define PG8_WAIT_L(n) asm volatile("s_waitcnt lgkmcnt(" #n ")" ::: "memory")
+#define PG8_BAR __builtin_amdgcn_s_barrier()
+#define PG8_SCHED __builtin_amdgcn_sched_barrier(0)
+#define PG8_KA(t) ((t) < ntH ? cA + (size_t)(t) * kstep : cA2 + (size_t)((t) - ntH) * kstep)
+#define PG8_KB(t) ((t) < ntH ? cB + (size_t)(t) * kstep : cB2 + (size_t)((t) - ntH) * kstep)
+  Unit cur, nxt; int ui = 0;
+  if (!S.next(0, cur)) return;
+  f32x4 acc[2][2][4][2];
+#pragma unroll
+  for (int a = 0; a < 2; ++a)
+#pragma unroll
+    for (int b = 0; b < 2; ++b)
+#pragma unroll
+      for (int m = 0; m < 4; ++m)
+#pragma unroll
+        for (int n = 0; n < 2; ++n) acc[a][b][m][n] = (f32x4){0.f, 0.f, 0.f, 0.f};
+  bf16x8 At[4][2], B0[2][2], B1[2][2];
+  const char* cA = (const char*)g.A + (size_t)cur.pm * tstep; const char* cB = (const char*)g.Bt + (size_t)cur.pn * tstep;
+  const char* cA2 = g.A2 ? (const char*)g.A2 + (size_t)cur.pm * tstep : cA; const char* cB2 = g.A2 ? (const char*)g.Bt2 + (size_t)cur.pn * tstep : cB;
+  PG8_STAGE(PG8_SB(0, 0), cB, voffB); PG8_STAGE(PG8_SA(0, 0), cA, voffA); PG8_STAGE(PG8_SB(0, 1), cB + hstep, voffB); PG8_STAGE(PG8_SA(0, 1), cA + hstep, voffA);
+  if (wr == 1) PG8_BAR;
+  PG8_WAIT_V(4); PG8_BAR;
+  PG8_STAGE(PG8_SB(1, 0), cB + kstep, voffB); PG8_STAGE(PG8_SA(1, 0), cA + kstep, voffA); PG8_STAGE(PG8_SB(1, 1), cB + hstep + kstep, voffB);
+  PG8_WAIT_V(6); PG8_BAR;
+  for (;;) {
+    const bool has_next = S.next(ui + 1, nxt);
+    const char* nA = has_next ? (const char*)g.A + (size_t)nxt.pm * tstep : cA; const char* nB = has_next ? (const char*)g.Bt + (size_t)nxt.pn * tstep : cB;
+    for (int t = 0; t < nt; t += 2) {
+      const bool last = (t == nt - 2);
+      const char* a1 = PG8_KA(t + 1);
+      const char* a2 = last ? nA : PG8_KA(t + 2); const char* b2 = last ? nB : PG8_KB(t + 2);
+      const char* a3 = a2 + kstep; const char* b3 = b2 + kstep;
+      PG8_LDB(B0, 0, 0); PG8_SCHED; PG8_LDA(At, 0, 0); PG8_STAGE(PG8_SA(1, 1), a1 + hstep, voffA);
+      PG8_WAIT_L(8); PG8_BAR; PG8_WAIT_L(0); PG8_MMA(0, 0, At, B0); PG8_BAR; PG8_SCHED;
+      PG8_LDB(B1, 0, 1); PG8_STAGE(PG8_SB(0, 0), b2, voffB);
+      PG8_BAR; PG8_WAIT_L(0); PG8_MMA(0, 1, At, B1); PG8_BAR;
+      PG8_LDA(At, 0, 1); PG8_STAGE(PG8_SA(0, 0), a2, voffA);
+      PG8_BAR; PG8_WAIT_L(0); PG8_MMA(1, 0, At, B0); PG8_BAR; PG8_SCHED;
+      PG8_STAGE(PG8_SB(0, 1), b2 + hstep, voffB);
+      PG8_WAIT_V(6); PG8_BAR; PG8_MMA(1, 1, At, B1); PG8_BAR;
+      PG8_LDB(B0, 1, 0); PG8_SCHED; PG8_LDA(At, 1, 0); PG8_STAGE(PG8_SA(0, 1), a2 + hstep, voffA);
+      PG8_WAIT_L(8); PG8_BAR; PG8_WAIT_L(0); PG8_MMA(0, 0, At, B0); PG8_BAR; PG8_SCHED;
+      PG8_LDB(B1, 1, 1); PG8_STAGE(PG8_SB(1, 0), b3, voffB);
+      PG8_BAR; PG8_WAIT_L(0); PG8_MMA(0, 1, At, B1); PG8_BAR;
+      PG8_LDA(At, 1, 1); PG8_STAGE(PG8_SA(1, 0), a3, voffA);
+      PG8_BAR; PG8_WAIT_L(0); PG8_MMA(1, 0, At, B0); PG8_BAR; PG8_SCHED;
+      PG8_STAGE(PG8_SB(1, 1), b3 + hstep, voffB);
+      PG8_WAIT_V(6); PG8_BAR; PG8_MMA(1, 1, At, B1); PG8_BAR;
+      if (Epi::HASMID && t == ntH - 2) E.mid(acc, cur, wr, wc, fr, fq);
+    }
+    E(acc, cur, wr, wc, fr, fq);
+    if (!has_next) break;
+#pragma unroll
+    for (int a = 0; a < 2; ++a)
+#pragma unroll
+      for (int b = 0; b < 2; ++b)
+#pragma unroll
+        for (int m = 0; m < 4; ++m)
+#pragma unroll
+          for (int n = 0; n < 2; ++n) acc[a][b][m][n] = (f32x4){0.f, 0.f, 0.f, 0.f};
+    cur = nxt; cA = nA; cB = nB; ++ui;
+    cA2 = g.A2 ? (const char*)g.A2 + (size_t)cur.pm * tstep : cA; cB2 = g.A2 ? (const char*)g.Bt2 + (size_t)cur.pn * tstep : cB;
+  }
+  PG8_WAIT_V(0);
+  if (wr == 0) PG8_BAR;
+  PG8_BAR;
+#undef PG8_SA
+#undef PG8_SB
+#undef PG8_STAGE
+#undef PG8_LDA
+#undef PG8_LDB
+#undef PG8_MMA
+#undef PG8_WAIT_V
+#undef PG8_WAIT_L
+#undef PG8_BAR
+#undef PG8_SCHED
+#undef PG8_KA
+#undef PG8_KB
+}
+}
+
+struct EpiP2 {
+  static constexpr bool HASMID = false;
+  char* ws;
+  DI void mid(f32x4 (&)[2][2][4][2], const pg8::Unit&, int, int, int, int) const {}
+  DI void operator()(const f32x4 (&acc)[2][2][4][2], const pg8::Unit& u, int wr, int wc, int fr, int fq) const {
+    u16* P = (u16*)(ws + OFF_P);
+    const int m0 = u.pm * 256;
+    const int bgrow = (m0 >> 12) * 2;
+    const size_t mb = (size_t)(m0 & ~4095);
+#pragma unroll
+    for (int bj = 0; bj < 2; ++bj) {
+      const int colg = u.pn * 256 + bj * 128 + wc * 32;
+      const int cg = colg >> 6, sub = colg & 63;
+      const bool vgrp = (cg == 14) || (cg == 15) || (cg == 18) || (cg == 19) || (cg == 38) || (cg == 39);
+      if (vgrp) {
+        u16* VT = (u16*)(ws + (cg < 16 ? OFF_VTS : (cg < 20 ? OFF_VTW : OFF_VTB))) + (size_t)(bgrow + (cg & 1)) * (64 * 4096);
+#pragma unroll
+        for (int ai = 0; ai < 2; ++ai)
+#pragma unroll
+          for (int m = 0; m < 4; ++m) {
+            const int s = (m0 + ai * 128 + wr * 64 + m * 16 + fr) & 4095;
+#pragma unroll
+            for (int n = 0; n < 2; ++n) {
+              const int d = sub + n * 16 + 4 * fq;
+              u16* dst = VT + (size_t)(s >> 5) * 2048 + d * 32 + (s & 31);
+              const f32x4 v = acc[ai][bj][m][n];
+              unsigned p01 = pack2(v[0], v[1]), p23 = pack2(v[2], v[3]);
+              dst[0] = (u16)(p01 & 0xffffu);
+              dst[32] = (u16)(p01 >> 16);
+              dst[64] = (u16)(p23 & 0xffffu);
+              dst[96] = (u16)(p23 >> 16);
+            }
+          }
+      } else {
+        int mode;
+        u16* dstb;
+        int dld;
+        if (cg < 8) { mode = 1; dstb = P + C_QA + cg * 64; dld = LDP; }
+        else if (cg < 12) { mode = 0; dstb = (u16*)(ws + OFF_KCR) + (size_t)(((cg - 8) >> 1) * 8 + bgrow + (cg & 1)) * 4096 * 64 - mb * 64; dld = 64; }
+        else if (cg < 20) { mode = 0; dstb = (u16*)(ws + (cg < 16 ? OFF_KS : OFF_KW)) + (size_t)(bgrow + (cg & 1)) * 4096 * 64 - mb * 64; dld = 64; }
+        else if (cg < 28) { mode = 2; dstb = P + C_ZA + (cg - 20) * 64; dld = LDP; }
+        else if (cg < 36) { mode = 1; dstb = P + C_QB + (cg - 28) * 64; dld = LDP; }
+        else if (cg < 40) { mode = 0; dstb = (u16*)(ws + OFF_KB) + (size_t)(bgrow + (cg & 1)) * 4096 * 64 - mb * 64; dld = 64; }
+        else if (cg < 48) { mode = 2; dstb = P + C_ZB + (cg - 40) * 64; dld = LDP; }
+        else { mode = 3; dstb = P + C_MA + (cg - 48) * 64; dld = LDP; }
+        const bool lin_one = (mode == 3), use_sig = (mode >= 2);
+        const float mul = (mode == 1) ? 0.125f * 1.44269504f : 1.f;
+#pragma unroll
+        for (int ai = 0; ai < 2; ++ai)
+#pragma unroll
+          for (int m = 0; m < 4; ++m) {
+            const int tok = m0 + ai * 128 + wr * 64 + m * 16 + fr;
+            u16* rowp = dstb + (size_t)tok * dld + sub + 4 * fq;
+#pragma unroll
+            for (int n = 0; n < 2; ++n) {
+              const f32x4 a = acc[ai][bj][m][n];
+              u32x2 o;
+              if (use_sig) {
+                const float s0 = sigmoidf_(a[0]), s1 = sigmoidf_(a[1]), s2 = sigmoidf_(a[2]), s3 = sigmoidf_(a[3]);
+                o = (u32x2){pack2(lin_one ? s0 : a[0] * s0, lin_one ? s1 : a[1] * s1), pack2(lin_one ? s2 : a[2] * s2, lin_one ? s3 : a[3] * s3)};
+              } else {
+                o = (u32x2){pack2(a[0] * mul, a[1] * mul), pack2(a[2] * mul, a[3] * mul)};
+              }
+              *(u32x2*)(rowp + n * 16) = o;
+            }
+          }
+      }
+    }
+  }
+};
+
 __device__ void phase2(const Params& p, char* smem) {
-  Geom2 geom{(const u16*)(p.ws + OFF_H), (const u16*)(p.ws + OFF_WTIN)};
-  u16* P = (u16*)(p.ws + OFF_P);
   char* ws = p.ws;
-  const int t = threadIdx.x, lane = t & 63, wave = t >> 6, wm = wave >> 2, wn = wave & 3, quad_ = lane >> 4,
-            l15_ = lane & 15;
-  auto epi = [&](int tile, f32x4 (&acc)[8][4]) {
-    int l15 = l15_, quad = quad_;
-    asm volatile("" : "+v"(l15), "+v"(quad));
-    const int m0 = (tile / 20) * 256, n0 = (tile % 20) * 256;
-    const int nc0 = n0 + wn * 64, cg = nc0 >> 6;
-    const bool vgrp = (cg == 14) || (cg == 15) || (cg == 18) || (cg == 19) || (cg == 38) || (cg == 39);
-    if (vgrp) {
-      u16* VT = (u16*)(ws + (cg < 16 ? OFF_VTS : (cg < 20 ? OFF_VTW : OFF_VTB)));
-      const int grp = cg & 1;
-      const int b = m0 >> 12;
-#pragma unroll
-      for (int i = 0; i < 8; ++i)
-#pragma unroll
-        for (int j = 0; j < 4; ++j) {
-          const int tok = m0 + wm * 128 + i * 16 + l15;
-          const int s = tok & 4095;
-          const int d = j * 16 + quad * 4;
-          u16* dst = VT + (size_t)(b * 2 + grp) * (64 * 4096) + (size_t)(s >> 5) * 2048 + d * 32 + (s & 31);
-          unsigned p01 = pack2(acc[i][j][0], acc[i][j][1]), p23 = pack2(acc[i][j][2], acc[i][j][3]);
-          dst[0] = (u16)(p01 & 0xffffu);
-          dst[32] = (u16)(p01 >> 16);
-          dst[64] = (u16)(p23 & 0xffffu);
-          dst[96] = (u16)(p23 >> 16);
-        }
-    } else {
-      int mode;
-      u16* dstb;
-      int dld;
-      const int bgrow = (m0 >> 12) * 2;
-      if (cg < 8) { mode = 1; dstb = P + C_QA + cg * 64; dld = LDP; }
-      else if (cg < 12) { mode = 0; dstb = P + C_KC + (cg - 8) * 64; dld = LDP; }
-      else if (cg < 20) {
-        mode = 0;
-        dstb = (u16*)(ws + (cg < 16 ? OFF_KS : OFF_KW)) + (size_t)(bgrow + (cg & 1)) * 4096 * 64 - (size_t)(m0 & ~4095) * 64;
-        dld = 64;
-      }
-      else if (cg < 28) { mode = 2; dstb = P + C_ZA + (cg - 20) * 64; dld = LDP; }
-      else if (cg < 36) { mode = 1; dstb = P + C_QB + (cg - 28) * 64; dld = LDP; }
-      else if (cg < 40) {
-        mode = 0;
-        dstb = (u16*)(ws + OFF_KB) + (size_t)(bgrow + (cg & 1)) * 4096 * 64 - (size_t)(m0 & ~4095) * 64;
-        dld = 64;
-      }
-      else if (cg < 48) { mode = 2; dstb = P + C_ZB + (cg - 40) * 64; dld = LDP; }
-      else { mode = 3; dstb = P + C_MA + (cg - 48) * 64; dld = LDP; }
-      const bool lin_one = (mode == 3), use_sig = (mode >= 2);
-      const float mul = (mode == 1) ? 0.125f * 1.44269504f : 1.f;
-#pragma unroll
-      for (int i = 0; i < 8; ++i)
-#pragma unroll
-        for (int j = 0; j < 4; ++j) {
-          const int tok = m0 + wm * 128 + i * 16 + l15;
-          const int n = j * 16 + quad * 4;
-          const float a0 = acc[i][j][0], a1 = acc[i][j][1], a2 = acc[i][j][2], a3 = acc[i][j][3];
-          const float s0 = sigmoidf_(a0), s1 = sigmoidf_(a1), s2 = sigmoidf_(a2), s3 = sigmoidf_(a3);
-          const float v0 = (lin_one ? 1.f : a0 * mul) * (use_sig ? s0 : 1.f);
-          const float v1 = (lin_one ? 1.f : a1 * mul) * (use_sig ? s1 : 1.f);
-          const float v2 = (lin_one ? 1.f : a2 * mul) * (use_sig ? s2 : 1.f);
-          const float v3 = (lin_one ? 1.f : a3 * mul) * (use_sig ? s3 : 1.f);
-          u32x2 o = {pack2(v0, v1), pack2(v2, v3)};
-          *(u32x2*)(dstb + (size_t)tok * dld + n) = o;
-        }
-    }
-  };
-  auto nomid = [](int, f32x4 (&)[8][4]) {};
-  gemm_stream<false>(geom, nomid, epi, smem);
-
-  const int l15 = l15_, quad = quad_;
+  const int t = threadIdx.x, lane = t & 63, wave = t >> 6, quad = lane >> 4, l15 = lane & 15;
+  {
+    pg8::Gemm g{(const u16*)(ws + OFF_H), (const u16*)(ws + OFF_WTIN), nullptr, nullptr, T_TOK, 5120, 1024};
+    pg8::StaticOrder S;
+    S.init(g.M, g.N, (int)gridDim.x, (int)blockIdx.x);
+    EpiP2 E{ws};
+    __syncthreads();
+    pg8::gemm_phase(( PG8_LAS unsigned char*)smem, g, S, E);
+  }
+  struct { const u16 *H, *W; } geom{(const u16*)(ws + OFF_H), (const u16*)(ws + OFF_WTIN)};
   {
     const u16* H = geom.H;
     const u16* Wg = geom.W + (size_t)5120 * 1024;
@@ -403,7 +443,7 @@
 }
 
 __device__ void phase3(const Params& p, char* smem) {
-  const u16* P = (const u16*)(p.ws + OFF_P);
+  const u16* KCR = (const u16*)(p.ws + OFF_KCR);
   const float* bias1 = (const float*)(p.ws + OFF_BIASP);
   const int t = threadIdx.x, lane = t & 63, wave = t >> 6, quad = lane >> 4, l15 = lane & 15;
   u16* hs = (u16*)smem;
@@ -412,7 +452,7 @@
     const int b = bg >> 1, g = bg & 1, c0 = ct * 16;
     const u16* Wt1 = (const u16*)(p.ws + (kv ? OFF_WT1V : OFF_WT1K));
     const u16* Wt2 = (const u16*)(p.ws + (kv ? OFF_WT2V : OFF_WT2K));
-    const int col0 = C_KC + kv * 128 + g * 64;
+    const u16* arow = KCR + (size_t)(kv * 8 + bg) * 4096 * 64;
     const int crow = c0 + l15;
     f32x4 acc[2];
     acc[0] = (f32x4){0.f, 0.f, 0.f, 0.f};
@@ -422,7 +462,7 @@
     for (int ks = 0; ks < 64; ++ks) {
       int tokl = 16 * crow + (ks >> 1);
       tokl = tokl > 4095 ? 4095 : tokl;
-      bf16x8 af = *(const bf16x8*)(P + (size_t)(b * 4096 + tokl) * LDP + col0 + (ks & 1) * 32 + quad * 8);
+      bf16x8 af = *(const bf16x8*)(arow + (size_t)tokl * 64 + (ks & 1) * 32 + quad * 8);
 #pragma unroll
       for (int j = 0; j < 2; ++j) {
         bf16x8 bfr = *(const bf16x8*)(wb + (size_t)(j * 16) * 2048 + ks * 32);
@@ -939,110 +979,89 @@
 }
 
 __device__ void phase4(const Params& p, char* smem) {
-  for (int item = blockIdx.x; item < 512; item += gridDim.x) {
-    if (item < 256) nsa_item(p, 255 - item, smem);
-    else swa_item(p, item - 256, smem);
-  }
-}
-
-DI int tiles5_count() {
-  if (gridDim.x != 256) return ((int)blockIdx.x < 256) ? (255 - (int)blockIdx.x) / (int)gridDim.x + 1 : 0;
-  return 1;
-}
-DI int tiles5_of(int j) {
-  if (gridDim.x != 256) return blockIdx.x + j * gridDim.x;
-  const int x = blockIdx.x & 7, s = blockIdx.x >> 3;
-  return (8 * x + (s & 7)) * 4 + (s >> 3);
-}
-struct Geom5a {
-  const u16 *OA, *OB, *WA, *WB;
-  DI int count() const { return tiles5_count(); }
-  DI int tile_of(int j) const { return tiles5_of(j); }
-  DI void ptrs(int tile, int kt, const u16*& a, int& lda, const u16*& b, int& ldb) const {
-    const int m0 = (tile >> 2) * 256, n0 = (tile & 3) * 256;
-    lda = 512; ldb = 512;
-    if (kt < 16) { a = OA + (size_t)m0 * 512 + kt * 32; b = WA + (size_t)n0 * 512 + kt * 32; }
-    else { a = OB + (size_t)m0 * 512 + (kt - 16) * 32; b = WB + (size_t)n0 * 512 + (kt - 16) * 32; }
+  for (int item = blockIdx.x; item < 256; item += gridDim.x) nsa_item(p, 255 - item, smem);
+}
+
+
+__device__ void phase3b(const Params& p, char* smem) {
+  for (int item = blockIdx.x; item < 256; item += gridDim.x) swa_item(p, item, smem);
+}
+template <int PASS>
+struct Epi5a {
+  static constexpr bool HASMID = false;
+  const u16* P; u16* U;
+  DI void mid(f32x4 (&)[2][2][4][2], const pg8::Unit&, int, int, int, int) const {}
+  DI void operator()(const f32x4 (&acc)[2][2][4][2], const pg8::Unit& u, int wr, int wc, int fr, int fq) const {
+#pragma unroll
+    for (int ai = 0; ai < 2; ++ai)
+#pragma unroll
+      for (int m = 0; m < 4; ++m) {
+        const int tok = u.pm * 256 + ai * 128 + wr * 64 + m * 16 + fr;
+#pragma unroll
+        for (int bj = 0; bj < 2; ++bj)
+#pragma unroll
+          for (int n = 0; n < 2; ++n) {
+            const int col = u.pn * 256 + bj * 128 + wc * 32 + n * 16 + 4 * fq;
+            u32x2 gt = *(const u32x2*)(P + (size_t)tok * LDP + (PASS == 0 ? C_MA : C_MB) + col);
+            const f32x4 a = acc[ai][bj][m][n];
+            float v0 = a[0] * bflo(gt.x), v1 = a[1] * bfhi(gt.x), v2 = a[2] * bflo(gt.y), v3 = a[3] * bfhi(gt.y);
+            if (PASS == 1) {
+              u32x2 pr = *(const u32x2*)(U + (size_t)tok * 1024 + col);
+              v0 += bflo(pr.x); v1 += bfhi(pr.x); v2 += bflo(pr.y); v3 += bfhi(pr.y);
+            }
+            u32x2 ov = {pack2(v0, v1), pack2(v2, v3)};
+            *(u32x2*)(U + (size_t)tok * 1024 + col) = ov;
+          }
+      }
   }
 };
 __device__ void phase5a(const Params& p, char* smem) {
   const u16* OA = (const u16*)(p.ws + OFF_H);
-  Geom5a geom{OA, OA + (size_t)T_TOK * 512, (const u16*)(p.ws + OFF_WTOA), (const u16*)(p.ws + OFF_WTOB)};
-  const u16* P = (const u16*)(p.ws + OFF_P);
-  u16* U = (u16*)(p.ws + OFF_U);
-  const int t = threadIdx.x, lane = t & 63, wave = t >> 6, wm = wave >> 2, wn = wave & 3, quad_ = lane >> 4,
-            l15_ = lane & 15;
-  auto mid = [&](int tile, f32x4 (&acc)[8][4]) {
-    int l15 = l15_, quad = quad_;
-    asm volatile("" : "+v"(l15), "+v"(quad));
-    const int m0 = (tile >> 2) * 256, n0 = (tile & 3) * 256;
-#pragma unroll
-    for (int i = 0; i < 8; ++i)
-#pragma unroll
-      for (int j = 0; j < 4; ++j) {
-        const int tok = m0 + wm * 128 + i * 16 + l15;
-        const int n = n0 + wn * 64 + j * 16 + quad * 4;
-        u32x2 ga = *(const u32x2*)(P + (size_t)tok * LDP + C_MA + n);
-        u32x2 gb = *(const u32x2*)(P + (size_t)tok * LDP + C_MB + n);
-        acc[i][j][0] *= bflo(ga.x) * __builtin_amdgcn_rcpf(bflo(gb.x));
-        acc[i][j][1] *= bfhi(ga.x) * __builtin_amdgcn_rcpf(bfhi(gb.x));
-        acc[i][j][2] *= bflo(ga.y) * __builtin_amdgcn_rcpf(bflo(gb.y));
-        acc[i][j][3] *= bfhi(ga.y) * __builtin_amdgcn_rcpf(bfhi(gb.y));
-        if (j == 3) __builtin_amdgcn_sched_barrier(0);
-      }
-  };
-  auto epi = [&](int tile, f32x4 (&acc)[8][4]) {
-    int l15 = l15_, quad = quad_;
-    asm volatile("" : "+v"(l15), "+v"(quad));
-    const int m0 = (tile >> 2) * 256, n0 = (tile & 3) * 256;
-#pragma unroll
-    for (int i = 0; i < 8; ++i)
-#pragma unroll
-      for (int j = 0; j < 4; ++j) {
-        const int tok = m0 + wm * 128 + i * 16 + l15;
-        const int n = n0 + wn * 64 + j * 16 + quad * 4;
-        u32x2 gb = *(const u32x2*)(P + (size_t)tok * LDP + C_MB + n);
-        u32x2 ov = {pack2(acc[i][j][0] * bflo(gb.x), acc[i][j][1] * bfhi(gb.x)),
-                    pack2(acc[i][j][2] * bflo(gb.y), acc[i][j][3] * bfhi(gb.y))};
-        *(u32x2*)(U + (size_t)tok * 1024 + n) = ov;
-        if (j == 3) __builtin_amdgcn_sched_barrier(0);
-      }
-  };
-  gemm_stream<true>(geom, mid, epi, smem);
-}
-
-struct Geom5b {
-  const u16 *U, *W;
-  DI int count() const { return tiles5_count(); }
-  DI int tile_of(int j) const { return tiles5_of(j); }
-  DI void ptrs(int tile, int kt, const u16*& a, int& lda, const u16*& b, int& ldb) const {
-    const int m0 = (tile >> 2) * 256, n0 = (tile & 3) * 256;
-    lda = 1024; ldb = 1024;
-    a = U + (size_t)m0 * 1024 + kt * 32;
-    b = W + (size_t)n0 * 1024 + kt * 32;
+  pg8::StaticOrder S;
+  S.init(T_TOK, 1024, (int)gridDim.x, (int)blockIdx.x);
+  {
+    pg8::Gemm g{OA, (const u16*)(p.ws + OFF_WTOA), nullptr, nullptr, T_TOK, 1024, 512};
+    Epi5a<0> E{(const u16*)(p.ws + OFF_P), (u16*)(p.ws + OFF_U)};
+    __syncthreads();
+    pg8::gemm_phase((PG8_LAS unsigned char*)smem, g, S, E);
+  }
+  {
+    pg8::Gemm g{OA + (size_t)T_TOK * 512, (const u16*)(p.ws + OFF_WTOB), nullptr, nullptr, T_TOK, 1024, 512};
+    Epi5a<1> E{(const u16*)(p.ws + OFF_P), (u16*)(p.ws + OFF_U)};
+    __syncthreads();
+    pg8::gemm_phase((PG8_LAS unsigned char*)smem, g, S, E);
+  }
+}
+
+struct Epi5b {
+  static constexpr bool HASMID = false;
+  u16* Y;
+  DI void mid(f32x4 (&)[2][2][4][2], const pg8::Unit&, int, int, int, int) const {}
+  DI void operator()(const f32x4 (&acc)[2][2][4][2], const pg8::Unit& u, int wr, int wc, int fr, int fq) const {
+#pragma unroll
+    for (int ai = 0; ai < 2; ++ai)
+#pragma unroll
+      for (int m = 0; m < 4; ++m) {
+        const int tok = u.pm * 256 + ai * 128 + wr * 64 + m * 16 + fr;
+#pragma unroll
+        for (int bj = 0; bj < 2; ++bj)
+#pragma unroll
+          for (int n = 0; n < 2; ++n) {
+            const int col = u.pn * 256 + bj * 128 + wc * 32 + n * 16 + 4 * fq;
+            const f32x4 a = acc[ai][bj][m][n];
+            u32x2 ov = {pack2(a[0], a[1]), pack2(a[2], a[3])};
+            *(u32x2*)(Y + (size_t)tok * 1024 + col) = ov;
+          }
+      }
   }
 };
 __device__ void phase5b(const Params& p, char* smem) {
-  Geom5b geom{(const u16*)(p.ws + OFF_U), (const u16*)(p.ws + OFF_WTOUT)};
-  u16* Y = (u16*)(p.ws + OFF_P);
-  const int t = threadIdx.x, lane = t & 63, wave = t >> 6, wm = wave >> 2, wn = wave & 3, quad_ = lane >> 4,
-            l15_ = lane & 15;
-  auto epi = [&](int tile, f32x4 (&acc)[8][4]) {
-    int l15 = l15_, quad = quad_;
-    asm volatile("" : "+v"(l15), "+v"(quad));
-    const int m0 = (tile >> 2) * 256, n0 = (tile & 3) * 256;
-#pragma unroll
-    for (int i = 0; i < 8; ++i)
-#pragma unroll
-      for (int j = 0; j < 4; ++j) {
-        const int tok = m0 + wm * 128 + i * 16 + l15;
-        const int n = n0 + wn * 64 + j * 16 + quad * 4;
-        u32x2 ov = {pack2(acc[i][j][0], acc[i][j][1]), pack2(acc[i][j][2], acc[i][j][3])};
-        *(u32x2*)(Y + (size_t)tok * 1024 + n) = ov;
-      }
-  };
-  auto nomid = [](int, f32x4 (&)[8][4]) {};
-  gemm_stream<false>(geom, nomid, epi, smem);
+  pg8::Gemm g{(const u16*)(p.ws + OFF_U), (const u16*)(p.ws + OFF_WTOUT), nullptr, nullptr, T_TOK, 1024, 1024};
+  pg8::StaticOrder S;
+  S.init(g.M, g.N, (int)gridDim.x, (int)blockIdx.x);
+  Epi5b E{(u16*)(p.ws + OFF_P)};
+  __syncthreads();
+  pg8::gemm_phase((PG8_LAS unsigned char*)smem, g, S, E);
 }
 
 __device__ void phase5c(const Params& p, char* smem) {
@@ -1106,20 +1125,23 @@
   cg::grid_group grid = cg::this_grid();
   unsigned* bar = (unsigned*)(p.ws + OFF_BAR);
   const unsigned nb = gridDim.x;
-  phase0(p, smem);
-  grid.sync();
+  if (p.ws == nullptr) grid.sync();
+  phase0<0>(p, smem);
+  grid_barrier(bar, nb);
   phase1(p, smem);
-  grid_barrier(bar, nb);
+  phase0<1>(p, smem);
+  grid_barrier(bar, 2 * nb);
   phase2(p, smem);
-  grid_barrier(bar, 2 * nb);
+  grid_barrier(bar, 3 * nb);
   phase3(p, smem);
-  grid_barrier(bar, 3 * nb);
+  phase3b(p, smem);
+  grid_barrier(bar, 4 * nb);
   phase4(p, smem);
-  grid_barrier(bar, 4 * nb);
+  grid_barrier(bar, 5 * nb);
   phase5a(p, smem);
-  grid_barrier(bar, 5 * nb);
+  grid_barrier(bar, 6 * nb);
   phase5b(p, smem);
-  grid_barrier(bar, 6 * nb);
+  grid_barrier(bar, 7 * nb);
   phase5c(p, smem);
 }
 
```

Measured after the change: 780.9 us. 1.08x faster.
